# Performance work log

Measured on AMD Instinct MI355X. Metric: run time of the kernel, lower is better.

Reference implementation:

```python
"""Hybrid post-norm (DeepNorm) decoder layer with three parallel causal token mixers and learned gated merge.

Inputs:
  x         (BATCH, SEQ, D_MODEL)      residual stream
  mem       (BATCH, MEM_LEN, D_MODEL)  fixed memory tokens (shared by all layers)
  positions (BATCH, SEQ) int32         absolute positions for rotary
  weights   stacked with a leading DEPTH axis
Output:
  (BATCH, SEQ, D_MODEL)

Per layer:
  z = x @ W_in  (one combined projection, columns partitioned among all mixers + gates)
  A: differential attention (8 heads, two softmax maps each, partial rotary on first 1/4 of q/k dims)
  B: chunked causal spatial gating (gMLP SGU, chunks of 128, 8 channel groups, lower-triangular W_s)
  C: cross-attention into memory tokens (4 heads, no positional scheme)
  m = sum_b sigmoid(gate_b) * (branch_b @ W_b);  x = LN(alpha*x + m @ W_out)
  x = LN(alpha*x + SwiGLU(x))
"""
import math
import jax, jax.numpy as jnp
from jax import lax
import numpy as np

D_MODEL = 1024
BATCH = 4
SEQ = 8192
DEPTH = 1

DA_HEADS = 8
DA_HEAD_DIM = 64
DA_V_DIM = 2 * DA_HEAD_DIM
DA_QK_WIDTH = DA_HEADS * 2 * DA_HEAD_DIM
DA_V_WIDTH = DA_HEADS * DA_V_DIM
ROPE_THETA = 500000.0
ROT_DIM = DA_HEAD_DIM // 4
Q_BLOCK = 128
SG_GROUPS = 8
SG_CHUNK = 128
SG_WIDTH = 1024
SG_GROUP_DIM = SG_WIDTH // SG_GROUPS
MEM_LEN = 256
XA_HEADS = 4
XA_HEAD_DIM = 256
XA_WIDTH = XA_HEADS * XA_HEAD_DIM
N_BRANCHES = 3
D_FF = int(math.ceil(8 * D_MODEL / 3 / 256)) * 256
ALPHA = (2 * DEPTH) ** 0.25
BETA = (8 * DEPTH) ** -0.25
LN_EPS = 1e-5
RMS_EPS = 1e-5

SPLIT_SIZES = (DA_QK_WIDTH, DA_QK_WIDTH, DA_V_WIDTH, SG_WIDTH, SG_WIDTH, XA_WIDTH, N_BRANCHES * D_MODEL)
SPLIT_POINTS = [int(i) for i in np.cumsum(SPLIT_SIZES)[:-1]]
IN_WIDTH = int(sum(SPLIT_SIZES))


def layer_norm(x, g, b):
    xf = x.astype(jnp.float32)
    mu = jnp.mean(xf, axis=-1, keepdims=True)
    var = jnp.mean(jnp.square(xf - mu), axis=-1, keepdims=True)
    y = (xf - mu) * lax.rsqrt(var + LN_EPS) * g.astype(jnp.float32) + b.astype(jnp.float32)
    return y.astype(x.dtype)


def rms_norm(x, g):
    xf = x.astype(jnp.float32)
    y = xf * lax.rsqrt(jnp.mean(jnp.square(xf), axis=-1, keepdims=True) + RMS_EPS) * g.astype(jnp.float32)
    return y.astype(x.dtype)


def apply_partial_rope(t, cos, sin):
    half = ROT_DIM // 2
    t1 = t[..., :half].astype(jnp.float32)
    t2 = t[..., half:ROT_DIM].astype(jnp.float32)
    rot = jnp.concatenate([t1 * cos - t2 * sin, t2 * cos + t1 * sin], axis=-1).astype(t.dtype)
    return jnp.concatenate([rot, t[..., ROT_DIM:]], axis=-1)


def diff_attention(q, k, v, lam):
    B, H, _, S, dh = q.shape
    dv = v.shape[-1]
    nblk = S // Q_BLOCK
    scale = dh ** -0.5
    qb = q.reshape(B, H, 2, nblk, Q_BLOCK, dh).transpose(3, 0, 1, 2, 4, 5)
    kpos = jnp.arange(S)

    def one_block(args):
        qblk, start = args
        s = jnp.einsum('bhmqd,bhmkd->bhmqk', qblk, k).astype(jnp.float32) * scale
        qpos = start + jnp.arange(Q_BLOCK)
        causal = kpos[None, :] <= qpos[:, None]
        p = jax.nn.softmax(jnp.where(causal, s, -jnp.inf), axis=-1)
        w = p[:, :, 0] - lam * p[:, :, 1]
        return jnp.einsum('bhqk,bhkd->bhqd', w.astype(v.dtype), v)

    starts = jnp.arange(nblk) * Q_BLOCK
    out = lax.map(one_block, (qb, starts))
    return out.transpose(1, 2, 0, 3, 4).reshape(B, H, S, dv)


def spatial_gating(u, v, w_s, b_s, norm_g, norm_b):
    B, S, _ = u.shape
    nc = S // SG_CHUNK
    v = layer_norm(v, norm_g, norm_b)
    vc = v.reshape(B, nc, SG_CHUNK, SG_GROUPS, SG_GROUP_DIM)
    causal = jnp.tril(jnp.ones((SG_CHUNK, SG_CHUNK), dtype=bool))
    ws = jnp.where(causal[None], w_s, jnp.zeros_like(w_s))
    s = jnp.einsum('gts,bcsgd->bctgd', ws, vc) + b_s.T[None, None, :, :, None]
    return u * s.reshape(B, S, SG_WIDTH)


def memory_cross_attention(xq, mem_kv):
    B, S, _ = xq.shape
    M = mem_kv.shape[1]
    q = xq.reshape(B, S, XA_HEADS, XA_HEAD_DIM)
    k, v = jnp.split(mem_kv, 2, axis=-1)
    k = k.reshape(B, M, XA_HEADS, XA_HEAD_DIM)
    v = v.reshape(B, M, XA_HEADS, XA_HEAD_DIM)
    s = jnp.einsum('bshd,bmhd->bhsm', q, k).astype(jnp.float32) * (XA_HEAD_DIM ** -0.5)
    p = jax.nn.softmax(s, axis=-1).astype(v.dtype)
    return jnp.einsum('bhsm,bmhd->bshd', p, v).reshape(B, S, XA_WIDTH)


def setup_inputs(seed: int = 0) -> dict:
    key = jax.random.key(seed)
    ks = jax.random.split(key, 32)
    f32 = jnp.float32
    L, D = DEPTH, D_MODEL

    def nrm(k, shape, scale):
        return jax.random.normal(k, shape, f32) * scale

    x = nrm(ks[0], (BATCH, SEQ, D), 1.0)
    mem = nrm(ks[1], (BATCH, MEM_LEN, D), 1.0)
    offsets = jax.random.randint(ks[2], (BATCH, 1), 0, 1024, dtype=jnp.int32)
    positions = (jnp.arange(SEQ, dtype=jnp.int32)[None, :] + offsets).astype(jnp.int32)
    return {
        "x": x,
        "mem": mem,
        "positions": positions,
        "w_in": nrm(ks[3], (L, D, IN_WIDTH), D ** -0.5),
        "lambda_q1": nrm(ks[4], (L, DA_HEAD_DIM), 0.1),
        "lambda_k1": nrm(ks[5], (L, DA_HEAD_DIM), 0.1),
        "lambda_q2": nrm(ks[6], (L, DA_HEAD_DIM), 0.1),
        "lambda_k2": nrm(ks[7], (L, DA_HEAD_DIM), 0.1),
        "da_subln_g": 1.0 + nrm(ks[8], (L, DA_V_DIM), 0.02),
        "sg_norm_g": 1.0 + nrm(ks[9], (L, SG_WIDTH), 0.02),
        "sg_norm_b": nrm(ks[10], (L, SG_WIDTH), 0.02),
        "sg_w_s": nrm(ks[11], (L, SG_GROUPS, SG_CHUNK, SG_CHUNK), SG_CHUNK ** -0.5),
        "sg_b_s": 1.0 + nrm(ks[12], (L, SG_GROUPS, SG_CHUNK), 0.1),
        "w_mem_kv": nrm(ks[13], (L, D, 2 * XA_WIDTH), D ** -0.5),
        "w_br_attn": nrm(ks[14], (L, DA_V_WIDTH, D), DA_V_WIDTH ** -0.5),
        "w_br_sg": nrm(ks[15], (L, SG_WIDTH, D), SG_WIDTH ** -0.5),
        "w_br_mem": nrm(ks[16], (L, XA_WIDTH, D), XA_WIDTH ** -0.5),
        "w_out": nrm(ks[17], (L, D, D), BETA * D ** -0.5),
        "ln1_g": 1.0 + nrm(ks[18], (L, D), 0.02),
        "ln1_b": nrm(ks[19], (L, D), 0.02),
        "w_ffn_in": nrm(ks[20], (L, D, 2 * D_FF), D ** -0.5),
        "w_ffn_out": nrm(ks[21], (L, D_FF, D), BETA * D_FF ** -0.5),
        "ln2_g": 1.0 + nrm(ks[22], (L, D), 0.02),
        "ln2_b": nrm(ks[23], (L, D), 0.02),
    }


def reference(x, mem, positions, w_in, lambda_q1, lambda_k1, lambda_q2, lambda_k2, da_subln_g,
              sg_norm_g, sg_norm_b, sg_w_s, sg_b_s, w_mem_kv, w_br_attn, w_br_sg, w_br_mem, w_out,
              ln1_g, ln1_b, w_ffn_in, w_ffn_out, ln2_g, ln2_b):
    B, S, D = x.shape
    f32 = jnp.float32
    half = ROT_DIM // 2
    inv_freq = ROPE_THETA ** (-jnp.arange(half, dtype=f32) * 2.0 / ROT_DIM)
    ang = positions.astype(f32)[..., None] * inv_freq
    cos = jnp.cos(ang)[:, :, None, None, :]
    sin = jnp.sin(ang)[:, :, None, None, :]

    for l in range(DEPTH):
        lambda_init = 0.8 - 0.6 * math.exp(-0.3 * l)
        z = x @ w_in[l]
        q, k, v, su, sv, xq, gl = jnp.split(z, SPLIT_POINTS, axis=-1)

        q = apply_partial_rope(q.reshape(B, S, DA_HEADS, 2, DA_HEAD_DIM), cos, sin)
        k = apply_partial_rope(k.reshape(B, S, DA_HEADS, 2, DA_HEAD_DIM), cos, sin)
        q = q.transpose(0, 2, 3, 1, 4)
        k = k.transpose(0, 2, 3, 1, 4)
        va = v.reshape(B, S, DA_HEADS, DA_V_DIM).transpose(0, 2, 1, 3)
        lam = (jnp.exp(jnp.sum(lambda_q1[l].astype(f32) * lambda_k1[l].astype(f32)))
               - jnp.exp(jnp.sum(lambda_q2[l].astype(f32) * lambda_k2[l].astype(f32)))
               + lambda_init)
        o_da = diff_attention(q, k, va, lam)
        o_da = rms_norm(o_da, da_subln_g[l]) * (1.0 - lambda_init)
        o_da = o_da.transpose(0, 2, 1, 3).reshape(B, S, DA_V_WIDTH)

        o_sg = spatial_gating(jax.nn.gelu(su), jax.nn.gelu(sv), sg_w_s[l], sg_b_s[l],
                              sg_norm_g[l], sg_norm_b[l])

        o_xa = memory_cross_attention(xq, mem @ w_mem_kv[l])

        g = jax.nn.sigmoid(gl).reshape(B, S, N_BRANCHES, D)
        merged = (g[:, :, 0] * (o_da @ w_br_attn[l])
                  + g[:, :, 1] * (o_sg @ w_br_sg[l])
                  + g[:, :, 2] * (o_xa @ w_br_mem[l]))
        x = layer_norm(ALPHA * x + merged @ w_out[l], ln1_g[l], ln1_b[l])

        a, b = jnp.split(x @ w_ffn_in[l], 2, axis=-1)
        x = layer_norm(ALPHA * x + (jax.nn.silu(a) * b) @ w_ffn_out[l], ln2_g[l], ln2_b[l])
    return x
```

## Files before the change

### kernel.hip

```cpp
#include <hip/hip_runtime.h>
#include <hip/hip_cooperative_groups.h>
#include <cstdio>
#include <cstdint>
namespace cg = cooperative_groups;
namespace pg8 {
#define PG8_LAS __attribute__((address_space(3)))
typedef unsigned short bf16_t;
typedef short bf16x8 __attribute__((ext_vector_type(8)));
typedef float f32x4 __attribute__((ext_vector_type(4)));
typedef unsigned u32x4 __attribute__((ext_vector_type(4)));
constexpr int BM = 256, BK = 64, HALF = 128, HTB = HALF * BK * 2  , STAGE_BYTES = 8 * HTB, NXCD = 8, WGM = 8;

__host__ __device__ __forceinline__ int lds_byte(int r, int c) { const int st = (r >> 4) * 2 + (c >> 5), rr = r & 15, cc = c & 31, ob = rr * 64 + cc * 2; return st * 1024 + (ob ^ (((ob >> 9) & 1) << 5)); }
__host__ __device__ __forceinline__ void stage_rc(int b, int& R, int& C) { const int st = b / 1024, sb = b % 1024, swz = sb ^ (((sb >> 9) & 1) << 5); R = (st >> 1) * 16 + swz / 64; C = (st & 1) * 32 + (swz % 64) / 2; }
__host__ __device__ __forceinline__ int perm32(int rho) { const int n = rho >> 4, i = rho & 15; return 8 * (i >> 2) + 4 * n + (i & 3); }

struct Unit { int pm, pn; };
struct Gemm { const bf16_t* A; const bf16_t* Bt; int M, N, K; };

struct StaticOrder {
    int nM, nN, nwg, G, c;
    __host__ __device__ void init(int M, int N, int G_, int c_) { nM = M / BM; nN = N / BM; nwg = nM * nN; G = G_; c = c_; }
    __host__ __device__ bool next(int i, Unit& u) const {
        const long L = (long)i * G + c; if (L >= nwg) return false;
        int wgid = (int)L; { const int q = nwg / NXCD, r = nwg % NXCD, xcd = wgid % NXCD, off = wgid / NXCD; wgid = (xcd < r ? xcd * (q + 1) : r * (q + 1) + (xcd - r) * q) + off; }
        const int nig = WGM * nN, gid = wgid / nig, fm = gid * WGM, gsz = (nM - fm) < WGM ? (nM - fm) : WGM;
        u.pm = fm + ((wgid % nig) % gsz); u.pn = (wgid % nig) / gsz; return true;
    }
    __device__ __forceinline__ void a_ready(const Unit&) const {}
    __device__ __forceinline__ void done(const Unit&) const {}
};

__device__ __forceinline__ unsigned cvt_pk_bf16(float lo, float hi) { unsigned r; asm volatile("v_cvt_pk_bf16_f32 %0, %1, %2" : "=v"(r) : "v"(lo), "v"(hi)); return r; }
typedef float f32x2 __attribute__((ext_vector_type(2)));
template <class Epi, class Sched, bool ALIGN_EPI = false, bool SP2 = false>
__device__ __forceinline__ void gemm_phase(PG8_LAS unsigned char* lds, const Gemm g, const Sched& S, const Epi& E) {
    const int tid = threadIdx.x, wid = __builtin_amdgcn_readfirstlane(tid >> 6), lane = tid & 63, wr = wid >> 2, wc = wid & 3, fr = lane & 15, fq = lane >> 4;
    const int K = g.K, nt = K / BK;
    unsigned voffA[2], voffB[2];
#pragma unroll
    for (int i = 0; i < 2; ++i) { int R, C; stage_rc(tid * 16 + i * 8192, R, C); const int Rb = Epi::PERM ? ((R & ~31) + perm32(R & 31)) : R;
        voffA[i] = (unsigned)(R * K + C) * 2u; voffB[i] = (unsigned)(Rb * K + C) * 2u; }
    const size_t kstep = (size_t)(BK * 2);
    const size_t hstep = (size_t)HALF * K * 2;
    const size_t tstep = 2 * hstep;
    const unsigned ldsw = (unsigned)wid * 1024u;
    const int aoff = lds_byte(wr * 64 + fr, fq * 8), boff = lds_byte(wc * 32 + fr, fq * 8);
#define PG8_SA(b, h) (((b) * 2 + (h)) * HTB)
#define PG8_SB(b, h) ((4 + (b) * 2 + (h)) * HTB)
#define PG8_STAGE(bufoff, gbase, voff) do { _Pragma("unroll") for (int _i = 0; _i < 2; ++_i) \
        __builtin_amdgcn_global_load_lds((const unsigned*)((const char*)(gbase) + (voff)[_i]), (PG8_LAS unsigned*)(lds + (bufoff) + ldsw + _i * 8192), 16, 0, 0); } while (0)
#define PG8_LDA(dst, b, h) do { _Pragma("unroll") for (int m = 0; m < 4; ++m) _Pragma("unroll") for (int k = 0; k < 2; ++k) dst[m][k] = *(const PG8_LAS bf16x8*)(lds + PG8_SA(b, h) + aoff + m * 2048 + k * 1024); } while (0)
#define PG8_LDB(dst, b, h) do { _Pragma("unroll") for (int n = 0; n < 2; ++n) _Pragma("unroll") for (int k = 0; k < 2; ++k) dst[n][k] = *(const PG8_LAS bf16x8*)(lds + PG8_SB(b, h) + boff + n * 2048 + k * 1024); } while (0)
#define PG8_MMA(ai, bj, At, Bt) do { __builtin_amdgcn_s_setprio(1); _Pragma("unroll") for (int m = 0; m < 4; ++m) _Pragma("unroll") for (int n = 0; n < 2; ++n) _Pragma("unroll") for (int k = 0; k < 2; ++k) \
        acc[ai][bj][m][n] = __builtin_amdgcn_mfma_f32_16x16x32_bf16(Bt[n][k], At[m][k], acc[ai][bj][m][n], 0, 0, 0); __builtin_amdgcn_s_setprio(0); } while (0)
#define PG8_WAIT_V(n) asm volatile("s_waitcnt vmcnt(" #n ")" ::: "memory")
#define PG8_WAIT_L(n) asm volatile("s_waitcnt lgkmcnt(" #n ")" ::: "memory")
#define PG8_BAR __builtin_amdgcn_s_barrier()
#define PG8_SCHED __builtin_amdgcn_sched_barrier(0)
    Unit cur, nxt; int ui = 0;
    if (!S.next(0, cur)) return;
    f32x4 acc[2][2][4][2];
#pragma unroll
    for (int a = 0; a < 2; ++a)
#pragma unroll
        for (int b = 0; b < 2; ++b)
#pragma unroll
            for (int m = 0; m < 4; ++m)
#pragma unroll
                for (int n = 0; n < 2; ++n) acc[a][b][m][n] = (f32x4){0.f, 0.f, 0.f, 0.f};
    bf16x8 At[4][2], B0[2][2], B1[2][2];
    const char* cA = (const char*)g.A + (size_t)cur.pm * tstep; const char* cB = (const char*)g.Bt + (size_t)cur.pn * tstep;
    S.a_ready(cur);
    if constexpr (SP2) {
        PG8_STAGE(PG8_SB(0, 0), cB, voffB); PG8_STAGE(PG8_SB(0, 1), cB + hstep, voffB); PG8_STAGE(PG8_SA(0, 0), cA, voffA); PG8_STAGE(PG8_SA(0, 1), cA + hstep, voffA);
        if (wr == 1) PG8_BAR;
        PG8_WAIT_V(2); PG8_BAR;
        PG8_STAGE(PG8_SB(1, 0), cB + kstep, voffB); PG8_STAGE(PG8_SA(1, 0), cA + kstep, voffA); PG8_STAGE(PG8_SB(1, 1), cB + hstep + kstep, voffB);
        PG8_WAIT_V(6); PG8_BAR;
    } else {
        PG8_STAGE(PG8_SB(0, 0), cB, voffB); PG8_STAGE(PG8_SA(0, 0), cA, voffA); PG8_STAGE(PG8_SB(0, 1), cB + hstep, voffB); PG8_STAGE(PG8_SA(0, 1), cA + hstep, voffA);
        if (wr == 1) PG8_BAR;
        PG8_WAIT_V(4); PG8_BAR;
        PG8_STAGE(PG8_SB(1, 0), cB + kstep, voffB); PG8_STAGE(PG8_SA(1, 0), cA + kstep, voffA); PG8_STAGE(PG8_SB(1, 1), cB + hstep + kstep, voffB);
        PG8_WAIT_V(6); PG8_BAR;
    }
    for (;;) {
        const bool has_next = S.next(ui + 1, nxt);
        const char* nA = has_next ? (const char*)g.A + (size_t)nxt.pm * tstep : cA; const char* nB = has_next ? (const char*)g.Bt + (size_t)nxt.pn * tstep : cB;
        for (int t = 0; t < nt; t += 2) {
            const bool last = (t == nt - 2);
            const char* a1 = cA + (size_t)(t + 1) * kstep;
            const char* a2 = last ? nA : cA + (size_t)(t + 2) * kstep; const char* b2 = last ? nB : cB + (size_t)(t + 2) * kstep;
            const char* a3 = a2 + kstep; const char* b3 = b2 + kstep;
            if (last && has_next) S.a_ready(nxt);
            if constexpr (SP2) {
            PG8_LDB(B0, 0, 0); PG8_LDB(B1, 0, 1); PG8_SCHED; PG8_LDA(At, 0, 0); PG8_STAGE(PG8_SA(1, 1), a1 + hstep, voffA);
            PG8_WAIT_V(8); PG8_WAIT_L(0); PG8_BAR; PG8_MMA(0, 0, At, B0); PG8_MMA(0, 1, At, B1); PG8_BAR; PG8_SCHED;
            PG8_LDA(At, 0, 1); PG8_STAGE(PG8_SB(0, 0), b2, voffB); PG8_STAGE(PG8_SB(0, 1), b2 + hstep, voffB); PG8_STAGE(PG8_SA(0, 0), a2, voffA);
            PG8_WAIT_V(8); PG8_WAIT_L(0); PG8_BAR; PG8_MMA(1, 0, At, B0); PG8_MMA(1, 1, At, B1); PG8_BAR; PG8_SCHED;
            PG8_LDB(B0, 1, 0); PG8_LDB(B1, 1, 1); PG8_SCHED; PG8_LDA(At, 1, 0); PG8_STAGE(PG8_SA(0, 1), a2 + hstep, voffA);
            PG8_WAIT_V(8); PG8_WAIT_L(0); PG8_BAR; PG8_MMA(0, 0, At, B0); PG8_MMA(0, 1, At, B1); PG8_BAR; PG8_SCHED;
            PG8_LDA(At, 1, 1); PG8_STAGE(PG8_SB(1, 0), b3, voffB); PG8_STAGE(PG8_SB(1, 1), b3 + hstep, voffB); PG8_STAGE(PG8_SA(1, 0), a3, voffA);
            PG8_WAIT_V(8); PG8_WAIT_L(0); PG8_BAR; PG8_MMA(1, 0, At, B0); PG8_MMA(1, 1, At, B1); PG8_BAR; PG8_SCHED;
            } else {
            PG8_LDB(B0, 0, 0); PG8_SCHED; PG8_LDA(At, 0, 0); PG8_STAGE(PG8_SA(1, 1), a1 + hstep, voffA);
            PG8_WAIT_L(8); PG8_BAR; PG8_WAIT_L(0); PG8_MMA(0, 0, At, B0); PG8_BAR; PG8_SCHED;
            PG8_LDB(B1, 0, 1); PG8_STAGE(PG8_SB(0, 0), b2, voffB);
            PG8_BAR; PG8_WAIT_L(0); PG8_MMA(0, 1, At, B1); PG8_BAR;
            PG8_LDA(At, 0, 1); PG8_STAGE(PG8_SA(0, 0), a2, voffA);
            PG8_BAR; PG8_WAIT_L(0); PG8_MMA(1, 0, At, B0); PG8_BAR; PG8_SCHED;
            PG8_STAGE(PG8_SB(0, 1), b2 + hstep, voffB);
            PG8_WAIT_V(6); PG8_BAR; PG8_MMA(1, 1, At, B1); PG8_BAR;
            PG8_LDB(B0, 1, 0); PG8_SCHED; PG8_LDA(At, 1, 0); PG8_STAGE(PG8_SA(0, 1), a2 + hstep, voffA);
            PG8_WAIT_L(8); PG8_BAR; PG8_WAIT_L(0); PG8_MMA(0, 0, At, B0); PG8_BAR; PG8_SCHED;
            PG8_LDB(B1, 1, 1); PG8_STAGE(PG8_SB(1, 0), b3, voffB);
            PG8_BAR; PG8_WAIT_L(0); PG8_MMA(0, 1, At, B1); PG8_BAR;
            PG8_LDA(At, 1, 1); PG8_STAGE(PG8_SA(1, 0), a3, voffA);
            PG8_BAR; PG8_WAIT_L(0); PG8_MMA(1, 0, At, B0); PG8_BAR; PG8_SCHED;
            PG8_STAGE(PG8_SB(1, 1), b3 + hstep, voffB);
            PG8_WAIT_V(6); PG8_BAR; PG8_MMA(1, 1, At, B1); PG8_BAR;
            }
        }
        if constexpr (ALIGN_EPI) { if (wr == 0) PG8_BAR; }
        if constexpr (!Epi::AFTER_DRAIN) { E(acc, cur, wr, wc, fr, fq); S.done(cur); }
        if (!has_next) break;
#pragma unroll
        for (int a = 0; a < 2; ++a)
#pragma unroll
            for (int b = 0; b < 2; ++b)
#pragma unroll
                for (int m = 0; m < 4; ++m)
#pragma unroll
                    for (int n = 0; n < 2; ++n) acc[a][b][m][n] = (f32x4){0.f, 0.f, 0.f, 0.f};
        cur = nxt; cA = nA; cB = nB; ++ui;
        if constexpr (ALIGN_EPI) { if (wr == 1) PG8_BAR; }
    }
    PG8_WAIT_V(0);
    if constexpr (!ALIGN_EPI) { if (wr == 0) PG8_BAR; }
    PG8_BAR;
    if constexpr (Epi::AFTER_DRAIN) { E.fused(acc, cur, wr, wc, fr, fq, lds, wid, lane); S.done(cur); }
#undef PG8_SA
#undef PG8_SB
#undef PG8_STAGE
#undef PG8_LDA
#undef PG8_LDB
#undef PG8_MMA
#undef PG8_WAIT_V
#undef PG8_WAIT_L
#undef PG8_BAR
#undef PG8_SCHED
}
}

constexpr int BATCH = 4, SEQ = 8192, DM = 1024, MTOK = BATCH * SEQ;
constexpr int MEMLEN = 256, DFF = 2816, NIN = 9216;
constexpr float ALPHA_RES = 1.189207115002721f;
constexpr float LOG2E = 1.4426950408889634f;
constexpr float QSCALE = 0.125f * LOG2E;
constexpr float XQSCALE = 0.0625f * LOG2E;
constexpr size_t MiB = 1u << 20, SLOT = 64 * MiB, SLOT_ELEMS = SLOT / 2;
constexpr size_t WS_WIN = 0, WS_WMKV = 18 * MiB, WS_WBR = 22 * MiB, WS_WOUT = 28 * MiB, WS_WFFI = 30 * MiB, WS_WFFO = 41 * MiB,
                 WS_MKV = 47 * MiB, WS_MEMB = 51 * MiB, WS_ROPE = 53 * MiB;
constexpr int LDS_BYTES = 147456;

typedef unsigned short bf16_t;
typedef short bf16x8 __attribute__((ext_vector_type(8)));
typedef short s16x4 __attribute__((ext_vector_type(4)));
typedef float f32x4 __attribute__((ext_vector_type(4)));
typedef float f32x16 __attribute__((ext_vector_type(16)));
typedef unsigned u32x4 __attribute__((ext_vector_type(4)));
typedef unsigned u32x2 __attribute__((ext_vector_type(2)));
#define LAS __attribute__((address_space(3)))
typedef LAS const char* lds_cptr;

__device__ __forceinline__ float bf2f(unsigned short b) { return __uint_as_float((unsigned)b << 16); }
__device__ __forceinline__ float bflo(unsigned w) { return __uint_as_float(w << 16); }
__device__ __forceinline__ float bfhi(unsigned w) { return __uint_as_float(w & 0xffff0000u); }
__device__ __forceinline__ unsigned pk(float lo, float hi) { return pg8::cvt_pk_bf16(lo, hi); }
__device__ __forceinline__ float fexp2(float x) { return __builtin_amdgcn_exp2f(x); }
__device__ __forceinline__ float frcp(float x) { return __builtin_amdgcn_rcpf(x); }
__device__ __forceinline__ float sigmoid_f(float x) { return frcp(1.0f + fexp2(-LOG2E * x)); }
__device__ __forceinline__ float silu_f(float x) { return x * sigmoid_f(x); }
__device__ __forceinline__ float gelu_tanh_f(float x) {
    const float u = 0.7978845608028654f * (x + 0.044715f * x * x * x);
    return x * frcp(1.0f + fexp2(-2.0f * LOG2E * u));
}
__device__ __forceinline__ float wave_sum(float v) {
#pragma unroll
    for (int o = 1; o < 64; o <<= 1) v += __shfl_xor(v, o);
    return v;
}

namespace pg8 {
struct EpiA {
    static constexpr bool PERM = true, AFTER_DRAIN = false;
    bf16_t* out0; const float* rope;
    __device__ __forceinline__ void operator()(const f32x4 (&acc)[2][2][4][2], const Unit& u, int wr, int wc, int fr, int fq) const {
        const int t = u.pn >> 2;
        bf16_t* base = out0 + (size_t)t * SLOT_ELEMS;
        const int row0 = u.pm * BM + wr * 64 + fr, col0 = (u.pn & 3) * BM + wc * 32 + 8 * fq;
        const bool do_rope = (t <= 1) && ((wc & 1) == 0);
        const float sgn = (fq == 0) ? -1.f : 1.f;
#pragma unroll
        for (int ai = 0; ai < 2; ++ai)
#pragma unroll
            for (int m = 0; m < 4; ++m) {
                const int row = row0 + ai * HALF + m * 16;
                bf16_t* rowp = base + (size_t)row * 1024 + col0;
                f32x4 cs0, cs1, sn0, sn1;
                if (do_rope) { const f32x4* rp = (const f32x4*)(rope + (size_t)row * 16); cs0 = rp[0]; cs1 = rp[1]; sn0 = rp[2]; sn1 = rp[3]; }
#pragma unroll
                for (int bj = 0; bj < 2; ++bj) {
                    f32x4 v0 = acc[ai][bj][m][0], v1 = acc[ai][bj][m][1];
                    if (do_rope) {
                        f32x4 p0, p1;
#pragma unroll
                        for (int j = 0; j < 4; ++j) { p0[j] = __shfl_xor(v0[j], 16); p1[j] = __shfl_xor(v1[j], 16); }
                        if (fq < 2) { v0 = v0 * cs0 + sgn * (p0 * sn0); v1 = v1 * cs1 + sgn * (p1 * sn1); }
                    }
                    if (t == 0) { v0 = v0 * QSCALE; v1 = v1 * QSCALE; }
                    else if (t == 5) { v0 = v0 * XQSCALE; v1 = v1 * XQSCALE; }
                    else if (t == 3 || t == 4) {
#pragma unroll
                        for (int j = 0; j < 4; ++j) { v0[j] = gelu_tanh_f(v0[j]); v1[j] = gelu_tanh_f(v1[j]); }
                    }
                    u32x4 w; w.x = cvt_pk_bf16(v0[0], v0[1]); w.y = cvt_pk_bf16(v0[2], v0[3]); w.z = cvt_pk_bf16(v1[0], v1[1]); w.w = cvt_pk_bf16(v1[2], v1[3]);
                    *(u32x4*)(rowp + bj * HALF) = w;
                }
            }
    }
};
template <int ACT> struct EpiStore {
    static constexpr bool PERM = true, AFTER_DRAIN = false;
    bf16_t* O; int ldc;
    __device__ __forceinline__ void operator()(const f32x4 (&acc)[2][2][4][2], const Unit& u, int wr, int wc, int fr, int fq) const {
        const int row0 = u.pm * BM + wr * 64 + fr, col0 = u.pn * BM + wc * 32 + 8 * fq;
#pragma unroll
        for (int ai = 0; ai < 2; ++ai)
#pragma unroll
            for (int m = 0; m < 4; ++m) {
                bf16_t* rowp = O + (size_t)(row0 + ai * HALF + m * 16) * ldc + col0;
#pragma unroll
                for (int bj = 0; bj < 2; ++bj) {
                    f32x4 v0 = acc[ai][bj][m][0], v1 = acc[ai][bj][m][1];
                    if (ACT == 1) {
#pragma unroll
                        for (int j = 0; j < 4; ++j) { v0[j] = sigmoid_f(v0[j]); v1[j] = sigmoid_f(v1[j]); }
                    }
                    u32x4 w; w.x = cvt_pk_bf16(v0[0], v0[1]); w.y = cvt_pk_bf16(v0[2], v0[3]); w.z = cvt_pk_bf16(v1[0], v1[1]); w.w = cvt_pk_bf16(v1[2], v1[3]);
                    *(u32x4*)(rowp + bj * HALF) = w;
                }
            }
    }
};
struct EpiMerge {
    static constexpr bool PERM = true, AFTER_DRAIN = false;
    const bf16_t* G; bf16_t* MG; int first;
    __device__ __forceinline__ void operator()(const f32x4 (&acc)[2][2][4][2], const Unit& u, int wr, int wc, int fr, int fq) const {
        const int row0 = u.pm * BM + wr * 64 + fr, col0 = u.pn * BM + wc * 32 + 8 * fq;
#pragma unroll
        for (int ai = 0; ai < 2; ++ai)
#pragma unroll
            for (int m = 0; m < 4; ++m) {
                const size_t off = (size_t)(row0 + ai * HALF + m * 16) * 1024 + col0;
#pragma unroll
                for (int bj = 0; bj < 2; ++bj) {
                    const f32x4 v0 = acc[ai][bj][m][0], v1 = acc[ai][bj][m][1];
                    const u32x4 g = *(const u32x4*)(G + off + bj * HALF);
                    float r[8];
                    r[0] = bflo(g.x) * v0[0]; r[1] = bfhi(g.x) * v0[1]; r[2] = bflo(g.y) * v0[2]; r[3] = bfhi(g.y) * v0[3];
                    r[4] = bflo(g.z) * v1[0]; r[5] = bfhi(g.z) * v1[1]; r[6] = bflo(g.w) * v1[2]; r[7] = bfhi(g.w) * v1[3];
                    if (!first) {
                        const u32x4 o = *(const u32x4*)(MG + off + bj * HALF);
                        r[0] += bflo(o.x); r[1] += bfhi(o.x); r[2] += bflo(o.y); r[3] += bfhi(o.y);
                        r[4] += bflo(o.z); r[5] += bfhi(o.z); r[6] += bflo(o.w); r[7] += bfhi(o.w);
                    }
                    u32x4 w; w.x = cvt_pk_bf16(r[0], r[1]); w.y = cvt_pk_bf16(r[2], r[3]); w.z = cvt_pk_bf16(r[4], r[5]); w.w = cvt_pk_bf16(r[6], r[7]);
                    *(u32x4*)(MG + off + bj * HALF) = w;
                }
            }
    }
};
struct EpiGM {
    static constexpr bool PERM = true, AFTER_DRAIN = false;
    bf16_t* G; bf16_t* MG; int mode;
    __device__ __forceinline__ void operator()(const f32x4 (&acc)[2][2][4][2], const Unit& u, int wr, int wc, int fr, int fq) const {
        const int row0 = u.pm * BM + wr * 64 + fr, col0 = u.pn * BM + wc * 32 + 8 * fq;
#pragma unroll
        for (int ai = 0; ai < 2; ++ai)
#pragma unroll
            for (int m = 0; m < 4; ++m) {
                const size_t off = (size_t)(row0 + ai * HALF + m * 16) * 1024 + col0;
#pragma unroll
                for (int bj = 0; bj < 2; ++bj) {
                    const f32x4 v0 = acc[ai][bj][m][0], v1 = acc[ai][bj][m][1];
                    float r[8];
                    if (mode == 0) {
#pragma unroll
                        for (int j = 0; j < 4; ++j) { r[j] = sigmoid_f(v0[j]); r[4 + j] = sigmoid_f(v1[j]); }
                        u32x4 w; w.x = cvt_pk_bf16(r[0], r[1]); w.y = cvt_pk_bf16(r[2], r[3]); w.z = cvt_pk_bf16(r[4], r[5]); w.w = cvt_pk_bf16(r[6], r[7]);
                        *(u32x4*)(G + off + bj * HALF) = w;
                    } else {
                        const u32x4 g = *(const u32x4*)(G + off + bj * HALF);
                        r[0] = bflo(g.x) * v0[0]; r[1] = bfhi(g.x) * v0[1]; r[2] = bflo(g.y) * v0[2]; r[3] = bfhi(g.y) * v0[3];
                        r[4] = bflo(g.z) * v1[0]; r[5] = bfhi(g.z) * v1[1]; r[6] = bflo(g.w) * v1[2]; r[7] = bfhi(g.w) * v1[3];
                        if (mode == 2) {
                            const u32x4 o = *(const u32x4*)(MG + off + bj * HALF);
                            r[0] += bflo(o.x); r[1] += bfhi(o.x); r[2] += bflo(o.y); r[3] += bfhi(o.y);
                            r[4] += bflo(o.z); r[5] += bfhi(o.z); r[6] += bflo(o.w); r[7] += bfhi(o.w);
                        }
                        u32x4 w; w.x = cvt_pk_bf16(r[0], r[1]); w.y = cvt_pk_bf16(r[2], r[3]); w.z = cvt_pk_bf16(r[4], r[5]); w.w = cvt_pk_bf16(r[6], r[7]);
                        *(u32x4*)(MG + off + bj * HALF) = w;
                    }
                }
            }
    }
};
struct EpiRes32 {
    static constexpr bool PERM = true, AFTER_DRAIN = false;
    const float* base; float* out; float alpha;
    __device__ __forceinline__ void operator()(const f32x4 (&acc)[2][2][4][2], const Unit& u, int wr, int wc, int fr, int fq) const {
        const int row0 = u.pm * BM + wr * 64 + fr, col0 = u.pn * BM + wc * 32 + 8 * fq;
#pragma unroll
        for (int ai = 0; ai < 2; ++ai)
#pragma unroll
            for (int m = 0; m < 4; ++m) {
                const size_t off = (size_t)(row0 + ai * HALF + m * 16) * 1024 + col0;
#pragma unroll
                for (int bj = 0; bj < 2; ++bj) {
                    const f32x4 b0 = *(const f32x4*)(base + off + bj * HALF), b1 = *(const f32x4*)(base + off + bj * HALF + 4);
                    const f32x4 o0 = b0 * alpha + acc[ai][bj][m][0], o1 = b1 * alpha + acc[ai][bj][m][1];
                    *(f32x4*)(out + off + bj * HALF) = o0; *(f32x4*)(out + off + bj * HALF + 4) = o1;
                }
            }
    }
};
struct EpiSwiglu {
    static constexpr bool PERM = true, AFTER_DRAIN = false;
    bf16_t* H;
    __device__ __forceinline__ void operator()(const f32x4 (&acc)[2][2][4][2], const Unit& u, int wr, int wc, int fr, int fq) const {
        const int row0 = u.pm * BM + wr * 64 + fr, col0 = u.pn * HALF + wc * 32 + 8 * fq;
#pragma unroll
        for (int ai = 0; ai < 2; ++ai)
#pragma unroll
            for (int m = 0; m < 4; ++m) {
                bf16_t* p = H + (size_t)(row0 + ai * HALF + m * 16) * DFF + col0;
                float r[8];
#pragma unroll
                for (int j = 0; j < 4; ++j) { r[j] = silu_f(acc[ai][0][m][0][j]) * acc[ai][1][m][0][j]; r[4 + j] = silu_f(acc[ai][0][m][1][j]) * acc[ai][1][m][1][j]; }
                u32x4 w; w.x = cvt_pk_bf16(r[0], r[1]); w.y = cvt_pk_bf16(r[2], r[3]); w.z = cvt_pk_bf16(r[4], r[5]); w.w = cvt_pk_bf16(r[6], r[7]);
                *(u32x4*)p = w;
            }
    }
};
}

__device__ __forceinline__ int crow(int r, int hi) { return (r & 3) + 8 * (r >> 2) + 4 * hi; }
typedef short v4i16_t __attribute__((ext_vector_type(4)));
__device__ __forceinline__ s16x4 vtr(lds_cptr p) { return __builtin_bit_cast(s16x4, __builtin_amdgcn_ds_read_tr16_b64_v4i16((LAS v4i16_t*)p)); }
__device__ __forceinline__ float swapmax(float m) {
    auto rr = __builtin_amdgcn_permlane32_swap(__float_as_uint(m), __float_as_uint(m), false, false);
    return fmaxf(__uint_as_float(rr[0]), __uint_as_float(rr[1]));
}
__device__ __forceinline__ float swapsum(float m) {
    auto rr = __builtin_amdgcn_permlane32_swap(__float_as_uint(m), __float_as_uint(m), false, false);
    return __uint_as_float(rr[0]) + __uint_as_float(rr[1]);
}
__device__ __forceinline__ void scale_rows(f32x16 (&o)[4], LAS float* wsf, float fac, int r32, int hi) {
    if (hi == 0) wsf[r32] = fac;
#pragma unroll
    for (int g = 0; g < 4; ++g) {
        const f32x4 a4 = *(LAS const f32x4*)(wsf + 8 * g + 4 * hi);
#pragma unroll
        for (int j = 0; j < 4; ++j)
#pragma unroll
            for (int db = 0; db < 4; ++db) o[db][4 * g + j] *= a4[j];
    }
}
__device__ __forceinline__ void softmax_pv(f32x16& p0, f32x16& p1, float& m, float& l, f32x16 (&o)[4], LAS float* wsf, lds_cptr vp, int r32, int hi) {
    float rm = fmaxf(p0[0], p1[0]);
#pragma unroll
    for (int r = 1; r < 16; ++r) rm = fmaxf(rm, fmaxf(p0[r], p1[r]));
    rm = swapmax(rm);
    if (__any(rm > m + 8.0f)) {
        const float mn = fmaxf(m, rm);
        const float alpha = fexp2(m - mn);
        m = mn; l *= alpha;
        scale_rows(o, wsf, alpha, r32, hi);
    }
    float s = 0.f;
#pragma unroll
    for (int r = 0; r < 16; ++r) { p0[r] = fexp2(p0[r] - m); p1[r] = fexp2(p1[r] - m); s += p0[r] + p1[r]; }
    l += s;
    u32x4 pw[4];
#pragma unroll
    for (int j = 0; j < 4; ++j) { pw[0][j] = pk(p0[2 * j], p0[2 * j + 1]); pw[1][j] = pk(p0[8 + 2 * j], p0[8 + 2 * j + 1]); pw[2][j] = pk(p1[2 * j], p1[2 * j + 1]); pw[3][j] = pk(p1[8 + 2 * j], p1[8 + 2 * j + 1]); }
#pragma unroll
    for (int db = 0; db < 4; ++db)
#pragma unroll
        for (int ks = 0; ks < 4; ++ks) {
            const s16x4 lo = vtr(vp + db * 4096 + ks * 1024), hh = vtr(vp + db * 4096 + ks * 1024 + 512);
            const bf16x8 vf = (bf16x8){lo[0], lo[1], lo[2], lo[3], hh[0], hh[1], hh[2], hh[3]};
            o[db] = __builtin_amdgcn_mfma_f32_32x32x16_bf16(__builtin_bit_cast(bf16x8, pw[ks]), vf, o[db], 0, 0, 0);
        }
}

constexpr int WSF_OFF = 139264;
constexpr int COMB_OFF = 65536, COMB_STRIDE = 136;

__device__ __forceinline__ void diff_unit(LAS unsigned char* l3, const bf16_t* Q, const bf16_t* K, const bf16_t* V, bf16_t* O, int b, int h, int qb, float lam, const float* subg) {
    const int tid = threadIdx.x, lane = tid & 63, r32 = lane & 31, hi = lane >> 5;
    const int wid = __builtin_amdgcn_readfirstlane(tid >> 6), map = wid & 1, qblk = wid >> 1;
    const long rowbase = (long)b * SEQ; const int q0 = qb * 128;
    const int NT = (q0 + 128) / 64;
    LAS float* wsf = (LAS float*)(l3 + WSF_OFF) + wid * 32;
    const bf16_t* ksrc = K + (rowbase + lane) * 1024 + h * 128 + wid * 8;
    const bf16_t* vsrc = V + (rowbase + 16 * (wid & 3) + (lane >> 2)) * 1024 + h * 128 + (wid >> 2) * 32 + (lane & 3) * 8;
    const int kdst = wid * 1024 + lane * 16, vdst = 16384 + wid * 1024 + lane * 16;
    const bf16_t* Qw = Q + (rowbase + q0 + qblk * 32 + r32) * 1024 + h * 128 + map * 64;
    bf16x8 qr[4];
#pragma unroll
    for (int d0 = 0; d0 < 4; ++d0) qr[d0] = *(const bf16x8*)(Qw + d0 * 16 + hi * 8);
    const lds_cptr kp = (lds_cptr)l3 + map * 8192 + hi * 1024 + r32 * 16;
    const lds_cptr vp = (lds_cptr)l3 + 16384 + ((lane >> 4) & 1) * 32 + (lane & 3) * 8 + (4 * hi + ((lane & 15) >> 2)) * 64;
    float m = -INFINITY, l = 0.f;
    f32x16 o[4];
#pragma unroll
    for (int db = 0; db < 4; ++db)
#pragma unroll
        for (int r = 0; r < 16; ++r) o[db][r] = 0.f;
    u32x4 sk0, sk1, sv0, sv1;
    sk0 = *(const u32x4*)(ksrc); sk1 = *(const u32x4*)(ksrc + 64); sv0 = *(const u32x4*)(vsrc); sv1 = *(const u32x4*)(vsrc + 64);
    *(LAS u32x4*)(l3 + kdst) = sk0; *(LAS u32x4*)(l3 + kdst + 8192) = sk1; *(LAS u32x4*)(l3 + vdst) = sv0; *(LAS u32x4*)(l3 + vdst + 8192) = sv1;
    __syncthreads();
    const int qlast = q0 + qblk * 32 + 31, qg = q0 + qblk * 32 + r32;
    for (int t = 0; t < NT; ++t) {
        const int cur = (t & 1) * 32768, nxt = 32768 - cur;
        const bool more = (t + 1 < NT);
        if (more) { const size_t adv = (size_t)(t + 1) * 64 * 1024;
            sk0 = *(const u32x4*)(ksrc + adv); sk1 = *(const u32x4*)(ksrc + adv + 64); sv0 = *(const u32x4*)(vsrc + adv); sv1 = *(const u32x4*)(vsrc + adv + 64); }
        if (t * 64 <= qlast) {
            f32x16 p0, p1;
#pragma unroll
            for (int r = 0; r < 16; ++r) { p0[r] = 0.f; p1[r] = 0.f; }
#pragma unroll
            for (int d0 = 0; d0 < 4; ++d0) {
                const bf16x8 k0 = *(LAS const bf16x8*)(kp + cur + d0 * 2048), k1 = *(LAS const bf16x8*)(kp + cur + d0 * 2048 + 512);
                p0 = __builtin_amdgcn_mfma_f32_32x32x16_bf16(k0, qr[d0], p0, 0, 0, 0);
                p1 = __builtin_amdgcn_mfma_f32_32x32x16_bf16(k1, qr[d0], p1, 0, 0, 0);
            }
            if (t >= NT - 2) {
                const int kb = t * 64 + 4 * hi;
#pragma unroll
                for (int r = 0; r < 16; ++r) { const int kv = kb + (r & 3) + 8 * (r >> 2); if (kv > qg) p0[r] = -INFINITY; if (kv + 32 > qg) p1[r] = -INFINITY; }
            }
            softmax_pv(p0, p1, m, l, o, wsf, vp + cur, r32, hi);
        }
        if (more) { *(LAS u32x4*)(l3 + nxt + kdst) = sk0; *(LAS u32x4*)(l3 + nxt + kdst + 8192) = sk1; *(LAS u32x4*)(l3 + nxt + vdst) = sv0; *(LAS u32x4*)(l3 + nxt + vdst + 8192) = sv1; }
        __syncthreads();
    }
    l = swapsum(l);
    scale_rows(o, wsf, 1.0f / l, r32, hi);
    LAS float* X = (LAS float*)(l3 + COMB_OFF) + qblk * (32 * COMB_STRIDE);
    if (map == 1) {
#pragma unroll
        for (int db = 0; db < 4; ++db)
#pragma unroll
            for (int r = 0; r < 16; ++r) X[crow(r, hi) * COMB_STRIDE + 32 * db + r32] = o[db][r];
    }
    __syncthreads();
    if (map == 0) {
#pragma unroll
        for (int db = 0; db < 4; ++db)
#pragma unroll
            for (int r = 0; r < 16; ++r) { const int idx = crow(r, hi) * COMB_STRIDE + 32 * db + r32; X[idx] = o[db][r] - lam * X[idx]; }
        const int q = lane >> 1, half = lane & 1;
        const LAS float* xr = X + q * COMB_STRIDE + half * 4;
        float ss = 0.f;
#pragma unroll
        for (int i = 0; i < 16; ++i) { const f32x4 v = *(LAS const f32x4*)(xr + 8 * i); ss += v[0] * v[0] + v[1] * v[1] + v[2] * v[2] + v[3] * v[3]; }
        ss += __shfl_xor(ss, 1);
        const float rstd = 0.8f / sqrtf(ss * (1.0f / 128.0f) + 1e-5f);
        bf16_t* orow = O + (rowbase + q0 + qblk * 32 + q) * 1024 + h * 128 + half * 4;
#pragma unroll
        for (int i = 0; i < 16; ++i) {
            const f32x4 v = *(LAS const f32x4*)(xr + 8 * i); const f32x4 g4 = *(const f32x4*)(subg + half * 4 + 8 * i);
            u32x2 w; w.x = pk(v[0] * rstd * g4[0], v[1] * rstd * g4[1]); w.y = pk(v[2] * rstd * g4[2], v[3] * rstd * g4[3]);
            *(u32x2*)(orow + 8 * i) = w;
        }
    }
    __syncthreads();
}

constexpr int CQ_OFF = 0, CK_OFF = 65536, CV_OFF = 98304;
__device__ __forceinline__ void cross_unit(LAS unsigned char* l3, const bf16_t* XQ, const bf16_t* MKV, bf16_t* O, int b, int hh, int qb) {
    const int tid = threadIdx.x, lane = tid & 63, r32 = lane & 31, hi = lane >> 5;
    const int wid = __builtin_amdgcn_readfirstlane(tid >> 6), half = wid & 1, qblk = wid >> 1;
    const long rowbase = (long)b * SEQ; const int q0 = qb * 128;
    LAS float* wsf = (LAS float*)(l3 + WSF_OFF) + wid * 32;
    {
        const int row = tid & 127, c0 = tid >> 7;
        const bf16_t* qs = XQ + (rowbase + q0 + row) * 1024 + hh * 256;
#pragma unroll
        for (int i = 0; i < 8; ++i) { const int c = c0 + 4 * i; const u32x4 v = *(const u32x4*)(qs + c * 8); *(LAS u32x4*)(l3 + CQ_OFF + c * 2048 + row * 16) = v; }
    }
    const lds_cptr qp = (lds_cptr)l3 + CQ_OFF + hi * 2048 + (qblk * 32 + r32) * 16;
    const lds_cptr kp = (lds_cptr)l3 + CK_OFF + hi * 1024 + r32 * 16;
    const lds_cptr vp = (lds_cptr)l3 + CV_OFF + half * 16384 + ((lane >> 4) & 1) * 32 + (lane & 3) * 8 + (4 * hi + ((lane & 15) >> 2)) * 64;
    float m = -INFINITY, l = 0.f;
    f32x16 o[4];
#pragma unroll
    for (int db = 0; db < 4; ++db)
#pragma unroll
        for (int r = 0; r < 16; ++r) o[db][r] = 0.f;
    const bf16_t* kvb = MKV + (size_t)(b * MEMLEN) * 2048;
    for (int t = 0; t < MEMLEN / 64; ++t) {
#pragma unroll
        for (int i = 0; i < 4; ++i) {
            const int c = wid + 8 * i;
            const u32x4 kv = *(const u32x4*)(kvb + (size_t)(t * 64 + lane) * 2048 + hh * 256 + c * 8);
            *(LAS u32x4*)(l3 + CK_OFF + c * 1024 + lane * 16) = kv;
            const int blk = wid + 8 * i, key = 16 * (blk & 3) + (lane >> 2), col = (blk >> 2) * 32 + (lane & 3) * 8;
            const u32x4 vv = *(const u32x4*)(kvb + (size_t)(t * 64 + key) * 2048 + 1024 + hh * 256 + col);
            *(LAS u32x4*)(l3 + CV_OFF + blk * 1024 + lane * 16) = vv;
        }
        __syncthreads();
        f32x16 p0, p1;
#pragma unroll
        for (int r = 0; r < 16; ++r) { p0[r] = 0.f; p1[r] = 0.f; }
#pragma unroll
        for (int d0 = 0; d0 < 16; ++d0) {
            const bf16x8 qf = *(LAS const bf16x8*)(qp + d0 * 4096);
            const bf16x8 k0 = *(LAS const bf16x8*)(kp + d0 * 2048), k1 = *(LAS const bf16x8*)(kp + d0 * 2048 + 512);
            p0 = __builtin_amdgcn_mfma_f32_32x32x16_bf16(k0, qf, p0, 0, 0, 0);
            p1 = __builtin_amdgcn_mfma_f32_32x32x16_bf16(k1, qf, p1, 0, 0, 0);
        }
        softmax_pv(p0, p1, m, l, o, wsf, vp, r32, hi);
        __syncthreads();
    }
    l = swapsum(l);
    scale_rows(o, wsf, 1.0f / l, r32, hi);
    bf16_t* ob = O + (rowbase + q0 + qblk * 32) * 1024 + hh * 256 + half * 128 + r32;
#pragma unroll
    for (int db = 0; db < 4; ++db)
#pragma unroll
        for (int r = 0; r < 16; ++r) ob[(size_t)crow(r, hi) * 1024 + 32 * db] = (bf16_t)(pk(o[db][r], 0.f) & 0xffffu);
}

constexpr int SG_V_OFF = 0, SG_ST_OFF = 32768;
__device__ __forceinline__ void sgu_unit(LAS unsigned char* l3, bf16_t* SU, const bf16_t* SV, int chunk, const float* Ws, const float* Bs, const float* gam, const float* bet) {
    const int tid = threadIdx.x, lane = tid & 63, r32 = lane & 31, hi = lane >> 5;
    const int wid = __builtin_amdgcn_readfirstlane(tid >> 6);
    LAS float* st = (LAS float*)(l3 + SG_ST_OFF);
    const size_t R0 = (size_t)chunk * 128;
    for (int rr = 0; rr < 16; ++rr) {
        const int row = wid * 16 + rr;
        const bf16_t* p = SV + (R0 + row) * 1024 + lane * 8;
        const u32x4 a = *(const u32x4*)p, c = *(const u32x4*)(p + 512);
        float v[16] = {bflo(a.x), bfhi(a.x), bflo(a.y), bfhi(a.y), bflo(a.z), bfhi(a.z), bflo(a.w), bfhi(a.w), bflo(c.x), bfhi(c.x), bflo(c.y), bfhi(c.y), bflo(c.z), bfhi(c.z), bflo(c.w), bfhi(c.w)};
        float s = 0.f;
#pragma unroll
        for (int j = 0; j < 16; ++j) s += v[j];
        const float mean = wave_sum(s) * (1.0f / 1024.0f);
        float q = 0.f;
#pragma unroll
        for (int j = 0; j < 16; ++j) { const float d = v[j] - mean; q += d * d; }
        const float rstd = 1.0f / sqrtf(wave_sum(q) * (1.0f / 1024.0f) + 1e-5f);
        if (lane == 0) { st[row * 2] = mean; st[row * 2 + 1] = rstd; }
    }
    __syncthreads();
    const int tb = wid >> 1, dh = wid & 1;
    const lds_cptr vp = (lds_cptr)l3 + SG_V_OFF + ((lane >> 4) & 1) * 32 + (lane & 3) * 8 + (4 * hi + ((lane & 15) >> 2)) * 64;
    for (int g = 0; g < 8; ++g) {
        {
            const int s = tid >> 2, db = tid & 3;
            const float mean = st[s * 2], rstd = st[s * 2 + 1];
            const bf16_t* p = SV + (R0 + s) * 1024 + g * 128 + db * 32;
            const float* gp = gam + g * 128 + db * 32; const float* bp = bet + g * 128 + db * 32;
#pragma unroll
            for (int c = 0; c < 4; ++c) {
                const u32x4 a = *(const u32x4*)(p + c * 8);
                const f32x4 g0 = *(const f32x4*)(gp + c * 8), g1 = *(const f32x4*)(gp + c * 8 + 4), b0 = *(const f32x4*)(bp + c * 8), b1 = *(const f32x4*)(bp + c * 8 + 4);
                u32x4 w;
                w.x = pk((bflo(a.x) - mean) * rstd * g0[0] + b0[0], (bfhi(a.x) - mean) * rstd * g0[1] + b0[1]);
                w.y = pk((bflo(a.y) - mean) * rstd * g0[2] + b0[2], (bfhi(a.y) - mean) * rstd * g0[3] + b0[3]);
                w.z = pk((bflo(a.z) - mean) * rstd * g1[0] + b1[0], (bfhi(a.z) - mean) * rstd * g1[1] + b1[1]);
                w.w = pk((bflo(a.w) - mean) * rstd * g1[2] + b1[2], (bfhi(a.w) - mean) * rstd * g1[3] + b1[3]);
                *(LAS u32x4*)(l3 + SG_V_OFF + (db * 8 + (s >> 4)) * 1024 + (s & 15) * 64 + c * 16) = w;
            }
        }
        __syncthreads();
        f32x16 acc[2];
#pragma unroll
        for (int j = 0; j < 2; ++j)
#pragma unroll
            for (int r = 0; r < 16; ++r) acc[j][r] = 0.f;
        const int trow = 32 * tb + r32;
        const float* wrow = Ws + ((size_t)g * 128 + trow) * 128;
        const int nks = 2 * tb + 2;
        for (int ks = 0; ks < nks; ++ks) {
            const int s0 = 16 * ks + 4 * hi;
            f32x4 wa = *(const f32x4*)(wrow + s0), wb = *(const f32x4*)(wrow + s0 + 8);
#pragma unroll
            for (int j = 0; j < 4; ++j) { if (s0 + j > trow) wa[j] = 0.f; if (s0 + 8 + j > trow) wb[j] = 0.f; }
            u32x4 aw; aw.x = pk(wa[0], wa[1]); aw.y = pk(wa[2], wa[3]); aw.z = pk(wb[0], wb[1]); aw.w = pk(wb[2], wb[3]);
#pragma unroll
            for (int j = 0; j < 2; ++j) {
                const int db = 2 * dh + j;
                const s16x4 lo = vtr(vp + (db * 8 + ks) * 1024), hh = vtr(vp + (db * 8 + ks) * 1024 + 512);
                const bf16x8 vf = (bf16x8){lo[0], lo[1], lo[2], lo[3], hh[0], hh[1], hh[2], hh[3]};
                acc[j] = __builtin_amdgcn_mfma_f32_32x32x16_bf16(__builtin_bit_cast(bf16x8, aw), vf, acc[j], 0, 0, 0);
            }
        }
#pragma unroll
        for (int r = 0; r < 16; ++r) {
            const int tt = 32 * tb + crow(r, hi);
            const float bsv = Bs[g * 128 + tt];
            bf16_t* up = SU + (R0 + tt) * 1024 + g * 128 + 64 * dh + r32;
#pragma unroll
            for (int j = 0; j < 2; ++j) { const float uval = bf2f(up[32 * j]); up[32 * j] = (bf16_t)(pk(uval * (acc[j][r] + bsv), 0.f) & 0xffffu); }
        }
        __syncthreads();
    }
}

__device__ __forceinline__ unsigned pk2(float lo, float hi) { return pk(lo, hi); }
__device__ __forceinline__ void transpose_item(const float* W, int K, int N, bf16_t* WT, int k0, int n0, int out_row0, LAS float* scr, int lane) {
#pragma unroll 8
    for (int i = 0; i < 32; ++i) { const int kk = 2 * i + (lane >> 5); scr[kk * 33 + (lane & 31)] = W[(size_t)(k0 + kk) * N + n0 + (lane & 31)]; }
    asm volatile("s_waitcnt lgkmcnt(0)" ::: "memory");
    const int c = lane & 7;
#pragma unroll
    for (int j = 0; j < 4; ++j) { const int n = (lane >> 3) + 8 * j; const LAS float* s = scr + (8 * c) * 33 + n;
        u32x4 o; o.x = pk2(s[0 * 33], s[1 * 33]); o.y = pk2(s[2 * 33], s[3 * 33]); o.z = pk2(s[4 * 33], s[5 * 33]); o.w = pk2(s[6 * 33], s[7 * 33]);
        *(u32x4*)(WT + (size_t)(out_row0 + n) * K + k0 + 8 * c) = o; }
    asm volatile("s_waitcnt lgkmcnt(0)" ::: "memory");
}
__device__ __forceinline__ void row_to_bf16(const float* xrow, bf16_t* orow, int lane) {
    const f32x4* xr = (const f32x4*)xrow + lane; u32x2* o8 = (u32x2*)orow + lane;
#pragma unroll
    for (int j = 0; j < 4; ++j) { const f32x4 v = xr[64 * j]; u32x2 w; w.x = pk(v[0], v[1]); w.y = pk(v[2], v[3]); o8[64 * j] = w; }
}
__device__ __forceinline__ void ln_row(float* row, const float* g, const float* bta, bf16_t* obf, int lane) {
    f32x4* xr = (f32x4*)row + lane; f32x4 v[4]; float s = 0.f;
#pragma unroll
    for (int j = 0; j < 4; ++j) { v[j] = xr[64 * j]; s += (v[j][0] + v[j][1]) + (v[j][2] + v[j][3]); }
    const float mean = wave_sum(s) * (1.0f / 1024.0f); float q = 0.f;
#pragma unroll
    for (int j = 0; j < 4; ++j) { v[j] = v[j] - mean; q += (v[j][0] * v[j][0] + v[j][1] * v[j][1]) + (v[j][2] * v[j][2] + v[j][3] * v[j][3]); }
    const float rstd = 1.0f / sqrtf(wave_sum(q) * (1.0f / 1024.0f) + 1e-5f);
#pragma unroll
    for (int j = 0; j < 4; ++j) {
        const f32x4 gg = ((const f32x4*)g)[lane + 64 * j], bb = ((const f32x4*)bta)[lane + 64 * j];
        const f32x4 y = v[j] * rstd * gg + bb;
        xr[64 * j] = y;
        if (obf) { u32x2 w; w.x = pk(y[0], y[1]); w.y = pk(y[2], y[3]); ((u32x2*)obf)[lane + 64 * j] = w; }
    }
}
__device__ __forceinline__ void sincos_d(float ang, float& c, float& s) {
    const double a = (double)ang; const double q = rint(a * 0.6366197723675814); const double y = a - q * 1.5707963267948966; const double y2 = y * y;
    const double sp = y * (1.0 + y2 * (-1.0 / 6 + y2 * (1.0 / 120 + y2 * (-1.0 / 5040 + y2 * (1.0 / 362880 + y2 * (-1.0 / 39916800))))));
    const double cp = 1.0 + y2 * (-0.5 + y2 * (1.0 / 24 + y2 * (-1.0 / 720 + y2 * (1.0 / 40320 + y2 * (-1.0 / 3628800 + y2 * (1.0 / 479001600))))));
    const int qi = ((int)q) & 3;
    const double cc = (qi == 0) ? cp : (qi == 1) ? -sp : (qi == 2) ? -cp : sp;
    const double ss = (qi == 0) ? sp : (qi == 1) ? cp : (qi == 2) ? -sp : -cp;
    c = (float)cc; s = (float)ss;
}

#ifndef PH_MASK
#define PH_MASK 0x1ff
#endif
__device__ __forceinline__ const void* karg_ptr(int k) {
    const char* p = (const char*)__builtin_amdgcn_kernarg_segment_ptr(); asm volatile("" : "+s"(p));
    const unsigned long long v = *(const unsigned long long*)(p + 8 * k);
    const unsigned lo = __builtin_amdgcn_readfirstlane((unsigned)v), hi = __builtin_amdgcn_readfirstlane((unsigned)(v >> 32));
    return (const void*)(((unsigned long long)hi << 32) | lo);
}
struct Args { const void* in[24]; float* out; unsigned char* ws; };

__global__ void __launch_bounds__(512, 2) fwd_kernel(Args a) {
    extern __shared__ __attribute__((aligned(16))) unsigned char lds[];
    cg::grid_group grid = cg::this_grid();
    const int tid = threadIdx.x, lane = tid & 63, wave = __builtin_amdgcn_readfirstlane(tid >> 6);
    const int G = gridDim.x, bx = blockIdx.x;
    const int vcu = (G % 8 == 0) ? (bx % 8) * (G / 8) + bx / 8 : bx;
    LAS unsigned char* l3 = (LAS unsigned char*)lds;
#define KARG(k) karg_ptr(k)
#define DECL_WS unsigned char* ws = (unsigned char*)KARG(25); float* out = (float*)KARG(24); (void)ws; (void)out; \
    bf16_t* WT_IN = (bf16_t*)(ws + WS_WIN); bf16_t* WT_MKV = (bf16_t*)(ws + WS_WMKV); bf16_t* WT_BR = (bf16_t*)(ws + WS_WBR); bf16_t* WT_OUT = (bf16_t*)(ws + WS_WOUT); \
    bf16_t* WT_FFI = (bf16_t*)(ws + WS_WFFI); bf16_t* WT_FFO = (bf16_t*)(ws + WS_WFFO); bf16_t* MKV = (bf16_t*)(ws + WS_MKV); bf16_t* MEMB = (bf16_t*)(ws + WS_MEMB); \
    float* ROPE = (float*)(ws + WS_ROPE); \
    bf16_t* XB = (bf16_t*)(ws + 1 * SLOT); bf16_t* QB = (bf16_t*)(ws + 2 * SLOT); bf16_t* KB = (bf16_t*)(ws + 3 * SLOT); bf16_t* VB = (bf16_t*)(ws + 4 * SLOT); \
    bf16_t* SUB = (bf16_t*)(ws + 5 * SLOT); bf16_t* SVB = (bf16_t*)(ws + 6 * SLOT); bf16_t* XQB = (bf16_t*)(ws + 7 * SLOT); \
    bf16_t* ODA = (bf16_t*)out; bf16_t* OXA = (bf16_t*)out + SLOT_ELEMS; \
    bf16_t* GB = QB; bf16_t* MGB = KB; bf16_t* X1B = VB; bf16_t* HB = SUB; \
    (void)WT_IN; (void)WT_MKV; (void)WT_BR; (void)WT_OUT; (void)WT_FFI; (void)WT_FFO; (void)MKV; (void)MEMB; (void)ROPE; (void)XB; (void)QB; (void)KB; (void)VB; (void)SUB; (void)SVB; (void)XQB; \
    (void)ODA; (void)OXA; (void)GB; (void)MGB; (void)X1B; (void)HB;
#if (PH_MASK >> 0) & 1
    {
        DECL_WS
        const float* x = (const float*)KARG(0); const float* mem = (const float*)KARG(1); const int* positions = (const int*)KARG(2); const float* w_in = (const float*)KARG(3);
        const float* w_mkv = (const float*)KARG(13); const float* w_br0 = (const float*)KARG(14); const float* w_br1 = (const float*)KARG(15); const float* w_br2 = (const float*)KARG(16);
        const float* w_out = (const float*)KARG(17); const float* w_ffi = (const float*)KARG(20); const float* w_ffo = (const float*)KARG(21);
        LAS float* scr = (LAS float*)(l3 + wave * 16384);
        const int gw = vcu * 8 + wave, NGW = G * 8;
        constexpr int I_IN = 16 * 288, I_MKV = 16 * 64, I_SQ = 16 * 32, I_FFI = 16 * 176, I_FFO = 44 * 32;
        constexpr int NITEMS = I_IN + I_MKV + 4 * I_SQ + I_FFI + I_FFO;
        for (int it = gw; it < NITEMS; it += NGW) {
            int r = it;
            if (r < I_IN) { const int nb = r % 288, kb = r / 288; transpose_item(w_in, 1024, NIN, WT_IN, kb * 64, nb * 32, nb * 32, scr, lane); continue; } r -= I_IN;
            if (r < I_MKV) { const int nb = r % 64, kb = r / 64; transpose_item(w_mkv, 1024, 2048, WT_MKV, kb * 64, nb * 32, nb * 32, scr, lane); continue; } r -= I_MKV;
            if (r < 3 * I_SQ) { const int w = r / I_SQ, rr = r % I_SQ, nb = rr % 32, kb = rr / 32; transpose_item(w == 0 ? w_br0 : (w == 1 ? w_br1 : w_br2), 1024, 1024, WT_BR + (size_t)w * 1024 * 1024, kb * 64, nb * 32, nb * 32, scr, lane); continue; } r -= 3 * I_SQ;
            if (r < I_SQ) { const int nb = r % 32, kb = r / 32; transpose_item(w_out, 1024, 1024, WT_OUT, kb * 64, nb * 32, nb * 32, scr, lane); continue; } r -= I_SQ;
            if (r < I_FFI) { const int nb = r % 176, kb = r / 176; const int n0 = nb * 32, hf = n0 / DFF, jn = n0 % DFF;
                transpose_item(w_ffi, 1024, 2 * DFF, WT_FFI, kb * 64, n0, 256 * (jn / 128) + 128 * hf + (jn % 128), scr, lane); continue; } r -= I_FFI;
            { const int nb = r % 32, kb = r / 32; transpose_item(w_ffo, DFF, 1024, WT_FFO, kb * 64, nb * 32, nb * 32, scr, lane); }
        }
        for (int m = gw; m < MTOK; m += NGW) row_to_bf16(x + (size_t)m * 1024, XB + (size_t)m * 1024, lane);
        for (int m = gw; m < BATCH * MEMLEN; m += NGW) row_to_bf16(mem + (size_t)m * 1024, MEMB + (size_t)m * 1024, lane);
        for (int idx = (vcu * 512 + tid); idx < MTOK * 8; idx += G * 512) {
            const int row = idx >> 3, i = idx & 7;
            const float invf = (i == 0) ? 1.0f : (i == 1) ? 0.1939227432012558f : (i == 2) ? 0.03760603070259094f : (i == 3) ? 0.007292664609849453f :
                               (i == 4) ? 0.0014142135623842478f : (i == 5) ? 0.00027424818836152554f : (i == 6) ? 5.3182957344688475e-05f : 1.0313385246263351e-05f;
            const float ang = (float)positions[row] * invf; float c, s; sincos_d(ang, c, s);
            ROPE[(size_t)row * 16 + i] = c; ROPE[(size_t)row * 16 + 8 + i] = s;
        }
    }
    grid.sync();
#endif
#if (PH_MASK >> 1) & 1
    {
        DECL_WS
        pg8::Gemm g{XB, WT_IN, MTOK, 6144, 1024}; pg8::StaticOrder S; S.init(MTOK, 6144, G, bx);
        pg8::EpiA E{QB, ROPE};
        pg8::gemm_phase<pg8::EpiA, pg8::StaticOrder, true, true>(l3, g, S, E);
        pg8::Gemm g2{MEMB, WT_MKV, BATCH * MEMLEN, 2048, 1024}; pg8::StaticOrder S2; S2.init(BATCH * MEMLEN, 2048, G, bx);
        pg8::EpiStore<0> E2{MKV, 2048};
        pg8::gemm_phase<pg8::EpiStore<0>, pg8::StaticOrder, true, true>(l3, g2, S2, E2);
    }
    grid.sync();
#endif
#if (PH_MASK >> 2) & 1
    {
        DECL_WS
        const float* lq1 = (const float*)KARG(4); const float* lk1 = (const float*)KARG(5); const float* lq2 = (const float*)KARG(6); const float* lk2 = (const float*)KARG(7);
        const float* subg = (const float*)KARG(8); const float* sg_g = (const float*)KARG(9); const float* sg_b = (const float*)KARG(10); const float* sg_ws = (const float*)KARG(11); const float* sg_bs = (const float*)KARG(12);
        float lam;
        { const float a1 = wave_sum(lq1[lane] * lk1[lane]), a2 = wave_sum(lq2[lane] * lk2[lane]); lam = expf(a1) - expf(a2) + 0.2f; }
        for (int i = 7; i >= 0; --i)
            for (int v = vcu; v < 256; v += G) {
                const int bh = v >> 3, s = v & 7, qb = 16 * (i >> 1) + ((i & 1) ? 15 - s : s);
                diff_unit(l3, QB, KB, VB, ODA, bh >> 3, bh & 7, qb, lam, subg);
            }
        for (int c = vcu; c < 256; c += G) sgu_unit(l3, SUB, SVB, c, sg_ws, sg_bs, sg_g, sg_b);
        for (int i = 0; i < 4; ++i)
            for (int v = vcu; v < 256; v += G) {
                const int c = v * 4 + i, bhh = c >> 6, qb = c & 63;
                cross_unit(l3, XQB, MKV, OXA, bhh >> 2, bhh & 3, qb);
                __syncthreads();
            }
    }
    grid.sync();
#endif
#if (PH_MASK >> 3) & 1
    {
        DECL_WS
#pragma unroll 1
        for (int step = 0; step < 6; ++step) {
            const int b = step >> 1; const bool isg = (step & 1) == 0;
            pg8::StaticOrder S; S.init(MTOK, 1024, G, bx);
            const bf16_t* Ap = isg ? (const bf16_t*)XB : (b == 0 ? (const bf16_t*)ODA : (b == 1 ? (const bf16_t*)SUB : (const bf16_t*)OXA));
            const bf16_t* Bp = isg ? (const bf16_t*)(WT_IN + (size_t)(6144 + 1024 * b) * 1024) : (const bf16_t*)(WT_BR + (size_t)b * 1024 * 1024);
            pg8::Gemm gg{Ap, Bp, MTOK, 1024, 1024};
            pg8::EpiGM Eg{GB, MGB, isg ? 0 : (b == 0 ? 1 : 2)};
            pg8::gemm_phase<pg8::EpiGM, pg8::StaticOrder, true, true>(l3, gg, S, Eg);
        }
    }
    grid.sync();
#endif
#if (PH_MASK >> 4) & 1
    {
        DECL_WS
        const float* x = (const float*)KARG(0);
        pg8::StaticOrder S; S.init(MTOK, 1024, G, bx);
        pg8::Gemm g{MGB, WT_OUT, MTOK, 1024, 1024};
        pg8::EpiRes32 E{x, out, ALPHA_RES};
        pg8::gemm_phase<pg8::EpiRes32, pg8::StaticOrder, true, true>(l3, g, S, E);
    }
    grid.sync();
#endif
#if (PH_MASK >> 5) & 1
    { DECL_WS const float* ln1g = (const float*)KARG(18); const float* ln1b = (const float*)KARG(19);
      const int gw = vcu * 8 + wave, NGW = G * 8; for (int m = gw; m < MTOK; m += NGW) ln_row(out + (size_t)m * 1024, ln1g, ln1b, X1B + (size_t)m * 1024, lane); }
    grid.sync();
#endif
#if (PH_MASK >> 6) & 1
    {
        DECL_WS
        pg8::StaticOrder S; S.init(MTOK, 2 * DFF, G, bx);
        pg8::Gemm g{X1B, WT_FFI, MTOK, 2 * DFF, 1024};
        pg8::EpiSwiglu E{HB};
        pg8::gemm_phase<pg8::EpiSwiglu, pg8::StaticOrder, true, true>(l3, g, S, E);
    }
    grid.sync();
#endif
#if (PH_MASK >> 7) & 1
    {
        DECL_WS
        pg8::StaticOrder S; S.init(MTOK, 1024, G, bx);
        pg8::Gemm g{HB, WT_FFO, MTOK, 1024, DFF};
        pg8::EpiRes32 E{out, out, ALPHA_RES};
        pg8::gemm_phase<pg8::EpiRes32, pg8::StaticOrder, true, true>(l3, g, S, E);
    }
    grid.sync();
#endif
#if (PH_MASK >> 8) & 1
    { DECL_WS const float* ln2g = (const float*)KARG(22); const float* ln2b = (const float*)KARG(23);
      const int gw = vcu * 8 + wave, NGW = G * 8; for (int m = gw; m < MTOK; m += NGW) ln_row(out + (size_t)m * 1024, ln2g, ln2b, nullptr, lane); }
#endif
}

extern "C" void kernel_launch(void* const* d_in, const int* in_sizes, int n_in, void* d_out, int out_size, void* d_ws, size_t ws_size, hipStream_t stream) {
    static int grid = 0;
    if (grid == 0) {
        int dev = 0, cus = 0, per_cu = 0;
        hipGetDevice(&dev);
        hipDeviceGetAttribute(&cus, hipDeviceAttributeMultiprocessorCount, dev);
        hipFuncSetAttribute((const void*)fwd_kernel, hipFuncAttributeMaxDynamicSharedMemorySize, LDS_BYTES);
        hipOccupancyMaxActiveBlocksPerMultiprocessor(&per_cu, (const void*)fwd_kernel, 512, LDS_BYTES);
        (void)hipGetLastError();
        if (per_cu < 1) per_cu = 1;
        grid = cus;
        if (n_in != 24 || ws_size < 8 * SLOT) fprintf(stderr, "kernel_launch: unexpected n_in %d or ws_size %zu\n", n_in, ws_size);
    }
    Args a{};
    for (int i = 0; i < 24; ++i) a.in[i] = d_in[i];
    a.out = (float*)d_out; a.ws = (unsigned char*)d_ws;
    void* args[] = {&a};
    hipError_t e = hipLaunchCooperativeKernel((const void*)fwd_kernel, dim3(grid), dim3(512), args, LDS_BYTES, stream);
    if (e != hipSuccess) fprintf(stderr, "cooperative launch failed: %s (grid %d)\n", hipGetErrorString(e), grid);
}
```

Baseline: 3.516 ms.

## Replace grid.sync with hierarchical XCD barrier and restructure softmax/PV scheduling

Swaps cooperative grid.sync for a custom two-level atomic barrier that counts blocks per XCD and then across XCDs, with spin timeouts and a control area in the workspace cleared by a memset before each launch. Separately rewrites the attention softmax: the running max is folded into the QK MFMA accumulator init (negm), lazy rescaling is kept, and V loads are double-buffered and interleaved with PV MFMAs behind sched_barrier pins. QK operand loads are batched ahead of the MFMAs and several asm register pins are added. The aim is lower barrier cost and better MFMA/LDS overlap. The costs are an extra memset launch and the risk that the hand-written barrier has ordering bugs.

```diff
diff --git a/kernel.hip b/kernel.hip
--- a/kernel.hip
+++ b/kernel.hip
@@ -35,7 +35,8 @@
 typedef float f32x2 __attribute__((ext_vector_type(2)));
 template <class Epi, class Sched, bool ALIGN_EPI = false, bool SP2 = false>
 __device__ __forceinline__ void gemm_phase(PG8_LAS unsigned char* lds, const Gemm g, const Sched& S, const Epi& E) {
-    const int tid = threadIdx.x, wid = __builtin_amdgcn_readfirstlane(tid >> 6), lane = tid & 63, wr = wid >> 2, wc = wid & 3, fr = lane & 15, fq = lane >> 4;
+    int tid_ = threadIdx.x; asm volatile("" : "+v"(tid_));
+    const int tid = tid_, wid = __builtin_amdgcn_readfirstlane(tid >> 6), lane = tid & 63, wr = wid >> 2, wc = wid & 3, fr = lane & 15, fq = lane >> 4;
     const int K = g.K, nt = K / BK;
     unsigned voffA[2], voffB[2];
 #pragma unroll
@@ -161,8 +162,8 @@
 constexpr float XQSCALE = 0.0625f * LOG2E;
 constexpr size_t MiB = 1u << 20, SLOT = 64 * MiB, SLOT_ELEMS = SLOT / 2;
 constexpr size_t WS_WIN = 0, WS_WMKV = 18 * MiB, WS_WBR = 22 * MiB, WS_WOUT = 28 * MiB, WS_WFFI = 30 * MiB, WS_WFFO = 41 * MiB,
-                 WS_MKV = 47 * MiB, WS_MEMB = 51 * MiB, WS_ROPE = 53 * MiB;
-constexpr int LDS_BYTES = 147456;
+                 WS_MKV = 47 * MiB, WS_MEMB = 51 * MiB, WS_ROPE = 53 * MiB, WS_CTL = 56 * MiB, CTL_BYTES = 16384;
+constexpr int LDS_BYTES = 147456, LDS_CTL_OFF = 147456 - 64;
 
 typedef unsigned short bf16_t;
 typedef short bf16x8 __attribute__((ext_vector_type(8)));
@@ -378,39 +379,63 @@
             for (int db = 0; db < 4; ++db) o[db][4 * g + j] *= a4[j];
     }
 }
-__device__ __forceinline__ void softmax_pv(f32x16& p0, f32x16& p1, float& m, float& l, f32x16 (&o)[4], LAS float* wsf, lds_cptr vp, int r32, int hi) {
-    float rm = fmaxf(p0[0], p1[0]);
-#pragma unroll
-    for (int r = 1; r < 16; ++r) rm = fmaxf(rm, fmaxf(p0[r], p1[r]));
-    rm = swapmax(rm);
-    if (__any(rm > m + 8.0f)) {
-        const float mn = fmaxf(m, rm);
-        const float alpha = fexp2(m - mn);
-        m = mn; l *= alpha;
+#define SCHED_PIN() __builtin_amdgcn_sched_barrier(0)
+__device__ __forceinline__ float max3f(float a, float b, float c) { return __builtin_fmaxf(__builtin_fmaxf(a, b), c); }
+__device__ __forceinline__ void softmax_pv(f32x16& p0, f32x16& p1, f32x16& negm, float& l, f32x16 (&o)[4], LAS float* wsf, lds_cptr vp, bool first, int r32, int hi) {
+    s16x4 va[8], vb[8];
+#define RDV(buf, db) _Pragma("unroll") for (int ks = 0; ks < 4; ++ks) { buf[2 * ks] = vtr(vp + (db) * 4096 + ks * 1024); buf[2 * ks + 1] = vtr(vp + (db) * 4096 + ks * 1024 + 512); }
+#define VF(buf, ks) ((bf16x8){buf[2 * (ks)][0], buf[2 * (ks)][1], buf[2 * (ks)][2], buf[2 * (ks)][3], buf[2 * (ks) + 1][0], buf[2 * (ks) + 1][1], buf[2 * (ks) + 1][2], buf[2 * (ks) + 1][3]})
+#define PVM(buf, db) _Pragma("unroll") for (int ks = 0; ks < 4; ++ks) o[db] = __builtin_amdgcn_mfma_f32_32x32x16_bf16(__builtin_bit_cast(bf16x8, pw[ks]), VF(buf, ks), o[db], 0, 0, 0);
+    RDV(va, 0)
+    SCHED_PIN();
+    float ra = max3f(p0[0], p0[1], p1[0]), rb = max3f(p0[2], p0[3], p1[1]);
+    ra = max3f(ra, p1[2], p1[3]);
+#pragma unroll
+    for (int r = 4; r < 16; r += 4) { ra = max3f(ra, p0[r], p0[r + 1]); rb = max3f(rb, p0[r + 2], p0[r + 3]); ra = max3f(ra, p1[r], p1[r + 1]); rb = max3f(rb, p1[r + 2], p1[r + 3]); }
+    const float rm = swapmax(__builtin_fmaxf(ra, rb));
+    if (first) {
+#pragma unroll
+        for (int r = 0; r < 16; ++r) { p0[r] -= rm; p1[r] -= rm; negm[r] = -rm; }
+    } else if (__any(rm > 8.0f)) {
+        const float dl = __builtin_fmaxf(rm, 0.f);
+#pragma unroll
+        for (int r = 0; r < 16; ++r) { p0[r] -= dl; p1[r] -= dl; negm[r] -= dl; }
+        const float alpha = fexp2(-dl);
+        l *= alpha;
         scale_rows(o, wsf, alpha, r32, hi);
     }
-    float s = 0.f;
-#pragma unroll
-    for (int r = 0; r < 16; ++r) { p0[r] = fexp2(p0[r] - m); p1[r] = fexp2(p1[r] - m); s += p0[r] + p1[r]; }
-    l += s;
+    float s0 = 0.f, s1 = 0.f;
+#pragma unroll
+    for (int r = 0; r < 16; ++r) { p0[r] = fexp2(p0[r]); p1[r] = fexp2(p1[r]); s0 += p0[r]; s1 += p1[r]; }
+    l += s0 + s1;
     u32x4 pw[4];
 #pragma unroll
     for (int j = 0; j < 4; ++j) { pw[0][j] = pk(p0[2 * j], p0[2 * j + 1]); pw[1][j] = pk(p0[8 + 2 * j], p0[8 + 2 * j + 1]); pw[2][j] = pk(p1[2 * j], p1[2 * j + 1]); pw[3][j] = pk(p1[8 + 2 * j], p1[8 + 2 * j + 1]); }
-#pragma unroll
-    for (int db = 0; db < 4; ++db)
-#pragma unroll
-        for (int ks = 0; ks < 4; ++ks) {
-            const s16x4 lo = vtr(vp + db * 4096 + ks * 1024), hh = vtr(vp + db * 4096 + ks * 1024 + 512);
-            const bf16x8 vf = (bf16x8){lo[0], lo[1], lo[2], lo[3], hh[0], hh[1], hh[2], hh[3]};
-            o[db] = __builtin_amdgcn_mfma_f32_32x32x16_bf16(__builtin_bit_cast(bf16x8, pw[ks]), vf, o[db], 0, 0, 0);
-        }
+    SCHED_PIN();
+    RDV(vb, 1)
+    SCHED_PIN();
+    PVM(va, 0)
+    SCHED_PIN();
+    RDV(va, 2)
+    SCHED_PIN();
+    PVM(vb, 1)
+    SCHED_PIN();
+    RDV(vb, 3)
+    SCHED_PIN();
+    PVM(va, 2)
+    SCHED_PIN();
+    PVM(vb, 3)
+#undef RDV
+#undef VF
+#undef PVM
 }
 
 constexpr int WSF_OFF = 139264;
 constexpr int COMB_OFF = 65536, COMB_STRIDE = 136;
 
 __device__ __forceinline__ void diff_unit(LAS unsigned char* l3, const bf16_t* Q, const bf16_t* K, const bf16_t* V, bf16_t* O, int b, int h, int qb, float lam, const float* subg) {
-    const int tid = threadIdx.x, lane = tid & 63, r32 = lane & 31, hi = lane >> 5;
+    int tid = threadIdx.x; asm volatile("" : "+v"(tid));
+    const int lane = tid & 63, r32 = lane & 31, hi = lane >> 5;
     const int wid = __builtin_amdgcn_readfirstlane(tid >> 6), map = wid & 1, qblk = wid >> 1;
     const long rowbase = (long)b * SEQ; const int q0 = qb * 128;
     const int NT = (q0 + 128) / 64;
@@ -424,8 +449,10 @@
     for (int d0 = 0; d0 < 4; ++d0) qr[d0] = *(const bf16x8*)(Qw + d0 * 16 + hi * 8);
     const lds_cptr kp = (lds_cptr)l3 + map * 8192 + hi * 1024 + r32 * 16;
     const lds_cptr vp = (lds_cptr)l3 + 16384 + ((lane >> 4) & 1) * 32 + (lane & 3) * 8 + (4 * hi + ((lane & 15) >> 2)) * 64;
-    float m = -INFINITY, l = 0.f;
-    f32x16 o[4];
+    float l = 0.f;
+    f32x16 o[4], negm;
+#pragma unroll
+    for (int r = 0; r < 16; ++r) negm[r] = 0.f;
 #pragma unroll
     for (int db = 0; db < 4; ++db)
 #pragma unroll
@@ -433,6 +460,7 @@
     u32x4 sk0, sk1, sv0, sv1;
     sk0 = *(const u32x4*)(ksrc); sk1 = *(const u32x4*)(ksrc + 64); sv0 = *(const u32x4*)(vsrc); sv1 = *(const u32x4*)(vsrc + 64);
     *(LAS u32x4*)(l3 + kdst) = sk0; *(LAS u32x4*)(l3 + kdst + 8192) = sk1; *(LAS u32x4*)(l3 + vdst) = sv0; *(LAS u32x4*)(l3 + vdst + 8192) = sv1;
+    asm volatile("" :: "v"(qr[0]), "v"(qr[1]), "v"(qr[2]), "v"(qr[3]));
     __syncthreads();
     const int qlast = q0 + qblk * 32 + 31, qg = q0 + qblk * 32 + r32;
     for (int t = 0; t < NT; ++t) {
@@ -442,20 +470,23 @@
             sk0 = *(const u32x4*)(ksrc + adv); sk1 = *(const u32x4*)(ksrc + adv + 64); sv0 = *(const u32x4*)(vsrc + adv); sv1 = *(const u32x4*)(vsrc + adv + 64); }
         if (t * 64 <= qlast) {
             f32x16 p0, p1;
-#pragma unroll
-            for (int r = 0; r < 16; ++r) { p0[r] = 0.f; p1[r] = 0.f; }
-#pragma unroll
-            for (int d0 = 0; d0 < 4; ++d0) {
-                const bf16x8 k0 = *(LAS const bf16x8*)(kp + cur + d0 * 2048), k1 = *(LAS const bf16x8*)(kp + cur + d0 * 2048 + 512);
-                p0 = __builtin_amdgcn_mfma_f32_32x32x16_bf16(k0, qr[d0], p0, 0, 0, 0);
-                p1 = __builtin_amdgcn_mfma_f32_32x32x16_bf16(k1, qr[d0], p1, 0, 0, 0);
+            bf16x8 kf[8];
+#pragma unroll
+            for (int d0 = 0; d0 < 4; ++d0) { kf[2 * d0] = *(LAS const bf16x8*)(kp + cur + d0 * 2048); kf[2 * d0 + 1] = *(LAS const bf16x8*)(kp + cur + d0 * 2048 + 512); }
+            SCHED_PIN();
+            p0 = __builtin_amdgcn_mfma_f32_32x32x16_bf16(kf[0], qr[0], negm, 0, 0, 0);
+            p1 = __builtin_amdgcn_mfma_f32_32x32x16_bf16(kf[1], qr[0], negm, 0, 0, 0);
+#pragma unroll
+            for (int d0 = 1; d0 < 4; ++d0) {
+                p0 = __builtin_amdgcn_mfma_f32_32x32x16_bf16(kf[2 * d0], qr[d0], p0, 0, 0, 0);
+                p1 = __builtin_amdgcn_mfma_f32_32x32x16_bf16(kf[2 * d0 + 1], qr[d0], p1, 0, 0, 0);
             }
             if (t >= NT - 2) {
                 const int kb = t * 64 + 4 * hi;
 #pragma unroll
                 for (int r = 0; r < 16; ++r) { const int kv = kb + (r & 3) + 8 * (r >> 2); if (kv > qg) p0[r] = -INFINITY; if (kv + 32 > qg) p1[r] = -INFINITY; }
             }
-            softmax_pv(p0, p1, m, l, o, wsf, vp + cur, r32, hi);
+            softmax_pv(p0, p1, negm, l, o, wsf, vp + cur, t == 0, r32, hi);
         }
         if (more) { *(LAS u32x4*)(l3 + nxt + kdst) = sk0; *(LAS u32x4*)(l3 + nxt + kdst + 8192) = sk1; *(LAS u32x4*)(l3 + nxt + vdst) = sv0; *(LAS u32x4*)(l3 + nxt + vdst + 8192) = sv1; }
         __syncthreads();
@@ -495,7 +526,8 @@
 
 constexpr int CQ_OFF = 0, CK_OFF = 65536, CV_OFF = 98304;
 __device__ __forceinline__ void cross_unit(LAS unsigned char* l3, const bf16_t* XQ, const bf16_t* MKV, bf16_t* O, int b, int hh, int qb) {
-    const int tid = threadIdx.x, lane = tid & 63, r32 = lane & 31, hi = lane >> 5;
+    int tid = threadIdx.x; asm volatile("" : "+v"(tid));
+    const int lane = tid & 63, r32 = lane & 31, hi = lane >> 5;
     const int wid = __builtin_amdgcn_readfirstlane(tid >> 6), half = wid & 1, qblk = wid >> 1;
     const long rowbase = (long)b * SEQ; const int q0 = qb * 128;
     LAS float* wsf = (LAS float*)(l3 + WSF_OFF) + wid * 32;
@@ -508,40 +540,48 @@
     const lds_cptr qp = (lds_cptr)l3 + CQ_OFF + hi * 2048 + (qblk * 32 + r32) * 16;
     const lds_cptr kp = (lds_cptr)l3 + CK_OFF + hi * 1024 + r32 * 16;
     const lds_cptr vp = (lds_cptr)l3 + CV_OFF + half * 16384 + ((lane >> 4) & 1) * 32 + (lane & 3) * 8 + (4 * hi + ((lane & 15) >> 2)) * 64;
-    float m = -INFINITY, l = 0.f;
-    f32x16 o[4];
+    float l = 0.f;
+    f32x16 o[4], negm;
+#pragma unroll
+    for (int r = 0; r < 16; ++r) negm[r] = 0.f;
 #pragma unroll
     for (int db = 0; db < 4; ++db)
 #pragma unroll
         for (int r = 0; r < 16; ++r) o[db][r] = 0.f;
     const bf16_t* kvb = MKV + (size_t)(b * MEMLEN) * 2048;
     for (int t = 0; t < MEMLEN / 64; ++t) {
+        int lane_t = lane; asm volatile("" : "+v"(lane_t));
 #pragma unroll
         for (int i = 0; i < 4; ++i) {
             const int c = wid + 8 * i;
-            const u32x4 kv = *(const u32x4*)(kvb + (size_t)(t * 64 + lane) * 2048 + hh * 256 + c * 8);
-            *(LAS u32x4*)(l3 + CK_OFF + c * 1024 + lane * 16) = kv;
-            const int blk = wid + 8 * i, key = 16 * (blk & 3) + (lane >> 2), col = (blk >> 2) * 32 + (lane & 3) * 8;
+            const u32x4 kv = *(const u32x4*)(kvb + (size_t)(t * 64 + lane_t) * 2048 + hh * 256 + c * 8);
+            *(LAS u32x4*)(l3 + CK_OFF + c * 1024 + lane_t * 16) = kv;
+            const int blk = wid + 8 * i, key = 16 * (blk & 3) + (lane_t >> 2), col = (blk >> 2) * 32 + (lane_t & 3) * 8;
             const u32x4 vv = *(const u32x4*)(kvb + (size_t)(t * 64 + key) * 2048 + 1024 + hh * 256 + col);
-            *(LAS u32x4*)(l3 + CV_OFF + blk * 1024 + lane * 16) = vv;
+            *(LAS u32x4*)(l3 + CV_OFF + blk * 1024 + lane_t * 16) = vv;
         }
         __syncthreads();
         f32x16 p0, p1;
 #pragma unroll
-        for (int r = 0; r < 16; ++r) { p0[r] = 0.f; p1[r] = 0.f; }
-#pragma unroll
-        for (int d0 = 0; d0 < 16; ++d0) {
-            const bf16x8 qf = *(LAS const bf16x8*)(qp + d0 * 4096);
-            const bf16x8 k0 = *(LAS const bf16x8*)(kp + d0 * 2048), k1 = *(LAS const bf16x8*)(kp + d0 * 2048 + 512);
-            p0 = __builtin_amdgcn_mfma_f32_32x32x16_bf16(k0, qf, p0, 0, 0, 0);
-            p1 = __builtin_amdgcn_mfma_f32_32x32x16_bf16(k1, qf, p1, 0, 0, 0);
-        }
-        softmax_pv(p0, p1, m, l, o, wsf, vp, r32, hi);
+        for (int dg = 0; dg < 4; ++dg) {
+            bf16x8 qf[4], k0[4], k1[4];
+#pragma unroll
+            for (int j = 0; j < 4; ++j) { const int d0 = dg * 4 + j; qf[j] = *(LAS const bf16x8*)(qp + d0 * 4096); k0[j] = *(LAS const bf16x8*)(kp + d0 * 2048); k1[j] = *(LAS const bf16x8*)(kp + d0 * 2048 + 512); }
+            SCHED_PIN();
+#pragma unroll
+            for (int j = 0; j < 4; ++j) {
+                if (dg == 0 && j == 0) { p0 = __builtin_amdgcn_mfma_f32_32x32x16_bf16(k0[j], qf[j], negm, 0, 0, 0); p1 = __builtin_amdgcn_mfma_f32_32x32x16_bf16(k1[j], qf[j], negm, 0, 0, 0); }
+                else { p0 = __builtin_amdgcn_mfma_f32_32x32x16_bf16(k0[j], qf[j], p0, 0, 0, 0); p1 = __builtin_amdgcn_mfma_f32_32x32x16_bf16(k1[j], qf[j], p1, 0, 0, 0); }
+            }
+            SCHED_PIN();
+        }
+        softmax_pv(p0, p1, negm, l, o, wsf, vp, t == 0, r32, hi);
         __syncthreads();
     }
     l = swapsum(l);
     scale_rows(o, wsf, 1.0f / l, r32, hi);
-    bf16_t* ob = O + (rowbase + q0 + qblk * 32) * 1024 + hh * 256 + half * 128 + r32;
+    int r32o = r32; asm volatile("" : "+v"(r32o));
+    bf16_t* ob = O + (rowbase + q0 + qblk * 32) * 1024 + hh * 256 + half * 128 + r32o;
 #pragma unroll
     for (int db = 0; db < 4; ++db)
 #pragma unroll
@@ -550,7 +590,8 @@
 
 constexpr int SG_V_OFF = 0, SG_ST_OFF = 32768;
 __device__ __forceinline__ void sgu_unit(LAS unsigned char* l3, bf16_t* SU, const bf16_t* SV, int chunk, const float* Ws, const float* Bs, const float* gam, const float* bet) {
-    const int tid = threadIdx.x, lane = tid & 63, r32 = lane & 31, hi = lane >> 5;
+    int tid = threadIdx.x; asm volatile("" : "+v"(tid));
+    const int lane = tid & 63, r32 = lane & 31, hi = lane >> 5;
     const int wid = __builtin_amdgcn_readfirstlane(tid >> 6);
     LAS float* st = (LAS float*)(l3 + SG_ST_OFF);
     const size_t R0 = (size_t)chunk * 128;
@@ -668,6 +709,74 @@
     c = (float)cc; s = (float)ss;
 }
 
+#define XB_TMO      128
+#define XB_XCNT(j)  (256  + 64 * (j))
+#define XB_XSUB(j)  (1280 + 64 * (j))
+#define XB_XGEN(j)  (2304 + 64 * (j))
+#define XB_TOP      3328
+#define XB_TOPGEN   3392
+#define XCD_BAR_WORDS 3456
+#define XB_SPIN_CAP (1u << 18)
+
+__device__ __forceinline__ unsigned xb_ld(unsigned* p)              { return __hip_atomic_load(p, __ATOMIC_RELAXED, __HIP_MEMORY_SCOPE_AGENT); }
+__device__ __forceinline__ unsigned xb_add(unsigned* p, unsigned v) { return __hip_atomic_fetch_add(p, v, __ATOMIC_RELAXED, __HIP_MEMORY_SCOPE_AGENT); }
+__device__ __forceinline__ unsigned xb_xcc_id() { return (unsigned)__builtin_amdgcn_s_getreg((3 << 11) | 20) & 0xFu; }
+#define XB_SPIN(cond, bar) do { unsigned _sp = 0; while (cond) { __builtin_amdgcn_s_sleep(1); \
+    if ((++_sp & 255u) == 0u) { if (xb_ld(&(bar)[XB_TMO])) break; if (_sp > XB_SPIN_CAP) { atomicAdd(&(bar)[XB_TMO], 1u); break; } } } } while (0)
+
+struct XcdBarrier {
+    unsigned* bar; unsigned x;
+    volatile LAS unsigned* st;
+};
+
+__device__ __forceinline__ XcdBarrier xcd_barrier_post(unsigned* bar, volatile LAS unsigned* st) {
+    XcdBarrier b; b.bar = bar; b.x = xb_xcc_id(); b.st = st;
+    if (threadIdx.x == 0) (void)xb_add(&bar[XB_XCNT(b.x)], 1u);
+    return b;
+}
+__device__ __forceinline__ void xcd_barrier_complete(unsigned* bar, unsigned x, unsigned& nloc, unsigned& nx) {
+    const unsigned G = gridDim.x * gridDim.y * gridDim.z;
+    unsigned sum, cnt, mine, sp = 0u;
+    for (;;) {
+        sum = 0u; cnt = 0u; mine = 0u;
+#pragma unroll
+        for (unsigned j = 0; j < 16; ++j) { const unsigned c = xb_ld(&bar[XB_XCNT(j)]); sum += c; cnt += (c > 0u) ? 1u : 0u; mine = (j == x) ? c : mine; }
+        if (sum == G) break;
+        __builtin_amdgcn_s_sleep(1);
+        if ((++sp & 255u) == 0u) { if (xb_ld(&bar[XB_TMO])) break; if (sp > XB_SPIN_CAP) { atomicAdd(&bar[XB_TMO], 1u); break; } }
+    }
+    nloc = mine > 0u ? mine : 1u; nx = cnt > 0u ? cnt : 1u;
+}
+
+__device__ __forceinline__ void xcd_barrier(const XcdBarrier& b) {
+    asm volatile("s_waitcnt vmcnt(0)" ::: "memory");
+    __syncthreads();
+    if (threadIdx.x == 0) {
+        unsigned* bar = b.bar;
+        __builtin_amdgcn_s_waitcnt(0);
+        unsigned nloc = b.st[0], nx = b.st[1];
+        if (nloc == 0u) { xcd_barrier_complete(bar, b.x, nloc, nx); b.st[0] = nloc; b.st[1] = nx; }
+        const unsigned old = xb_add(&bar[XB_XSUB(b.x)], 1u);
+        const unsigned gen = old / nloc;
+        if (old + 1u == (gen + 1u) * nloc) {
+            __builtin_amdgcn_fence(__ATOMIC_RELEASE, "agent");
+            asm volatile("s_waitcnt vmcnt(0)" ::: "memory");
+            const unsigned og = xb_add(&bar[XB_TOP], 1u);
+            const unsigned tg = og / nx;
+            if (og + 1u == (tg + 1u) * nx) xb_add(&bar[XB_TOPGEN], 1u);
+            else XB_SPIN(xb_ld(&bar[XB_TOPGEN]) == tg, bar);
+            __builtin_amdgcn_fence(__ATOMIC_ACQUIRE, "agent");
+            xb_add(&bar[XB_XGEN(b.x)], 1u);
+            asm volatile("s_waitcnt vmcnt(0)" ::: "memory");
+        } else {
+            XB_SPIN(xb_ld(&bar[XB_XGEN(b.x)]) == gen, bar);
+            __builtin_amdgcn_fence(__ATOMIC_ACQUIRE, "agent");
+            asm volatile("s_waitcnt vmcnt(0)" ::: "memory");
+        }
+    }
+    __syncthreads();
+}
+
 #ifndef PH_MASK
 #define PH_MASK 0x1ff
 #endif
@@ -675,10 +784,12 @@
     const char* p = (const char*)__builtin_amdgcn_kernarg_segment_ptr(); asm volatile("" : "+s"(p));
     const unsigned long long v = *(const unsigned long long*)(p + 8 * k);
     const unsigned lo = __builtin_amdgcn_readfirstlane((unsigned)v), hi = __builtin_amdgcn_readfirstlane((unsigned)(v >> 32));
-    return (const void*)(((unsigned long long)hi << 32) | lo);
+    typedef __attribute__((address_space(1))) const void* gptr_t;
+    return (const void*)(gptr_t)(((unsigned long long)hi << 32) | lo);
 }
 struct Args { const void* in[24]; float* out; unsigned char* ws; };
 
+#define KARG(k) karg_ptr(k)
 __global__ void __launch_bounds__(512, 2) fwd_kernel(Args a) {
     extern __shared__ __attribute__((aligned(16))) unsigned char lds[];
     cg::grid_group grid = cg::this_grid();
@@ -686,7 +797,9 @@
     const int G = gridDim.x, bx = blockIdx.x;
     const int vcu = (G % 8 == 0) ? (bx % 8) * (G / 8) + bx / 8 : bx;
     LAS unsigned char* l3 = (LAS unsigned char*)lds;
-#define KARG(k) karg_ptr(k)
+    if (tid < 16) ((LAS unsigned*)(l3 + LDS_CTL_OFF))[tid] = 0u;
+    __syncthreads();
+    XcdBarrier xbar = xcd_barrier_post((unsigned*)((unsigned char*)KARG(25) + WS_CTL), (volatile LAS unsigned*)(l3 + LDS_CTL_OFF));
 #define DECL_WS unsigned char* ws = (unsigned char*)KARG(25); float* out = (float*)KARG(24); (void)ws; (void)out; \
     bf16_t* WT_IN = (bf16_t*)(ws + WS_WIN); bf16_t* WT_MKV = (bf16_t*)(ws + WS_WMKV); bf16_t* WT_BR = (bf16_t*)(ws + WS_WBR); bf16_t* WT_OUT = (bf16_t*)(ws + WS_WOUT); \
     bf16_t* WT_FFI = (bf16_t*)(ws + WS_WFFI); bf16_t* WT_FFO = (bf16_t*)(ws + WS_WFFO); bf16_t* MKV = (bf16_t*)(ws + WS_MKV); bf16_t* MEMB = (bf16_t*)(ws + WS_MEMB); \
@@ -739,7 +852,7 @@
         pg8::EpiStore<0> E2{MKV, 2048};
         pg8::gemm_phase<pg8::EpiStore<0>, pg8::StaticOrder, true, true>(l3, g2, S2, E2);
     }
-    grid.sync();
+    xcd_barrier(xbar);
 #endif
 #if (PH_MASK >> 2) & 1
     {
@@ -748,12 +861,20 @@
         const float* subg = (const float*)KARG(8); const float* sg_g = (const float*)KARG(9); const float* sg_b = (const float*)KARG(10); const float* sg_ws = (const float*)KARG(11); const float* sg_bs = (const float*)KARG(12);
         float lam;
         { const float a1 = wave_sum(lq1[lane] * lk1[lane]), a2 = wave_sum(lq2[lane] * lk2[lane]); lam = expf(a1) - expf(a2) + 0.2f; }
+#ifndef DIFF_REP
+#define DIFF_REP 1
+#endif
+        for (int rep = 0; rep < DIFF_REP; ++rep)
         for (int i = 7; i >= 0; --i)
             for (int v = vcu; v < 256; v += G) {
                 const int bh = v >> 3, s = v & 7, qb = 16 * (i >> 1) + ((i & 1) ? 15 - s : s);
                 diff_unit(l3, QB, KB, VB, ODA, bh >> 3, bh & 7, qb, lam, subg);
             }
         for (int c = vcu; c < 256; c += G) sgu_unit(l3, SUB, SVB, c, sg_ws, sg_bs, sg_g, sg_b);
+#ifndef CROSS_REP
+#define CROSS_REP 1
+#endif
+        for (int rep = 0; rep < CROSS_REP; ++rep)
         for (int i = 0; i < 4; ++i)
             for (int v = vcu; v < 256; v += G) {
                 const int c = v * 4 + i, bhh = c >> 6, qb = c & 63;
@@ -761,7 +882,7 @@
                 __syncthreads();
             }
     }
-    grid.sync();
+    xcd_barrier(xbar);
 #endif
 #if (PH_MASK >> 3) & 1
     {
@@ -777,7 +898,7 @@
             pg8::gemm_phase<pg8::EpiGM, pg8::StaticOrder, true, true>(l3, gg, S, Eg);
         }
     }
-    grid.sync();
+    xcd_barrier(xbar);
 #endif
 #if (PH_MASK >> 4) & 1
     {
@@ -788,12 +909,12 @@
         pg8::EpiRes32 E{x, out, ALPHA_RES};
         pg8::gemm_phase<pg8::EpiRes32, pg8::StaticOrder, true, true>(l3, g, S, E);
     }
-    grid.sync();
+    xcd_barrier(xbar);
 #endif
 #if (PH_MASK >> 5) & 1
     { DECL_WS const float* ln1g = (const float*)KARG(18); const float* ln1b = (const float*)KARG(19);
       const int gw = vcu * 8 + wave, NGW = G * 8; for (int m = gw; m < MTOK; m += NGW) ln_row(out + (size_t)m * 1024, ln1g, ln1b, X1B + (size_t)m * 1024, lane); }
-    grid.sync();
+    xcd_barrier(xbar);
 #endif
 #if (PH_MASK >> 6) & 1
     {
@@ -803,7 +924,7 @@
         pg8::EpiSwiglu E{HB};
         pg8::gemm_phase<pg8::EpiSwiglu, pg8::StaticOrder, true, true>(l3, g, S, E);
     }
-    grid.sync();
+    xcd_barrier(xbar);
 #endif
 #if (PH_MASK >> 7) & 1
     {
@@ -813,7 +934,7 @@
         pg8::EpiRes32 E{out, out, ALPHA_RES};
         pg8::gemm_phase<pg8::EpiRes32, pg8::StaticOrder, true, true>(l3, g, S, E);
     }
-    grid.sync();
+    xcd_barrier(xbar);
 #endif
 #if (PH_MASK >> 8) & 1
     { DECL_WS const float* ln2g = (const float*)KARG(22); const float* ln2b = (const float*)KARG(23);
@@ -834,6 +955,7 @@
         grid = cus;
         if (n_in != 24 || ws_size < 8 * SLOT) fprintf(stderr, "kernel_launch: unexpected n_in %d or ws_size %zu\n", n_in, ws_size);
     }
+    (void)hipMemsetAsync((unsigned char*)d_ws + WS_CTL, 0, CTL_BYTES, stream);
     Args a{};
     for (int i = 0; i < 24; ++i) a.in[i] = d_in[i];
     a.out = (float*)d_out; a.ws = (unsigned char*)d_ws;
```

New measurement: 3.104 ms. -11.7%, faster.
